# Optimization experiments

Hardware: AMD Instinct MI355X
Metric: run time of the kernel (lower is better)

The kernel has to match this reference:

```python
"""Hybrid autoregressive decoder trunk: DEPTH post-norm (DeepNorm) layers.

Each layer runs four causal token mixers in parallel on the same post-normed
residual stream: an S5 complex-diagonal state-space layer, DeepSeek-V3 style
multi-head latent attention, HGRN2 gated linear recurrence and RetNet retention.
Each branch is projected to D_MODEL, the branches are summed under per-channel
sigmoid gates and passed through one output projection. A dense SwiGLU (even
layers) or a top-2-of-8 SwiGLU mixture of experts (odd layers) follows, together
with a gated per-layer input embedding.

Inputs:  x (BATCH, SEQ, D_MODEL) f32, p (DEPTH, BATCH, SEQ, PLE_DIM) f32,
         positions (BATCH, SEQ) int32, per-layer parameters stacked on axis 0.
Output:  (BATCH, SEQ, D_MODEL).
"""
import math
import jax
import jax.numpy as jnp
from jax import lax

D_MODEL = 1024
BATCH = 8
SEQ = 2048
DEPTH = 4

PLE_DIM = 256
MIX_WIDTH = 256
N_BRANCH = 4
S5_WIDTH = MIX_WIDTH
S5_GROUP = 16
S5_GROUPS = S5_WIDTH // S5_GROUP
S5_STATE = 64
MLA_HEADS = 4
MLA_NOPE = 64
MLA_ROPE = 32
MLA_V = 64
MLA_Q_LORA = 192
MLA_KV_LORA = 128
Q_BLOCK = 128
HG_HEADS = 4
HG_K = 64
HG_V = 64
HG_CHUNK = 16
RET_HEADS = 4
RET_K = 64
RET_V = 64
RET_CHUNK = 64
D_FF = 3584
N_EXPERTS = 8
TOP_K = 2
D_FF_EXPERT = 3584
MOE_BLOCK = 128
N_DENSE = (DEPTH + 1) // 2
N_MOE = DEPTH // 2
ROPE_BASE = 10000.0
EPS = 1e-5
NEG_INF = -1e30
ALPHA = (2 * DEPTH) ** 0.25
BETA = (8 * DEPTH) ** -0.25
IN_SPLITS = (S5_WIDTH, MLA_Q_LORA, MLA_KV_LORA, MLA_ROPE,
             HG_HEADS * HG_K, HG_HEADS * HG_K, HG_HEADS * HG_V, HG_HEADS * HG_V,
             RET_HEADS * RET_K, RET_HEADS * RET_K, RET_HEADS * RET_V, RET_HEADS * RET_V,
             N_BRANCH * D_MODEL)
D_IN = sum(IN_SPLITS)


def layer_norm(x, g, b):
    xf = x.astype(jnp.float32)
    mu = jnp.mean(xf, axis=-1, keepdims=True)
    var = jnp.mean(jnp.square(xf - mu), axis=-1, keepdims=True)
    return ((xf - mu) * lax.rsqrt(var + EPS) * g + b).astype(x.dtype)


def rms_norm(x, g):
    xf = x.astype(jnp.float32)
    return (xf * lax.rsqrt(jnp.mean(xf * xf, axis=-1, keepdims=True) + EPS) * g).astype(x.dtype)


def split_columns(h, sizes):
    out, start = [], 0
    for n in sizes:
        out.append(h[..., start:start + n])
        start += n
    return out


def rope_tables(positions, dim):
    half = dim // 2
    inv_freq = ROPE_BASE ** (-jnp.arange(half, dtype=jnp.float32) / half)
    ang = positions.astype(jnp.float32)[..., None] * inv_freq
    return jnp.cos(ang)[:, :, None, :], jnp.sin(ang)[:, :, None, :]


def apply_rope(x, cos, sin):
    half = x.shape[-1] // 2
    x1, x2 = x[..., :half], x[..., half:]
    return jnp.concatenate([x1 * cos - x2 * sin, x2 * cos + x1 * sin], axis=-1).astype(x.dtype)


def _complex_affine_combine(left, right):
    a1r, a1i, b1r, b1i = left
    a2r, a2i, b2r, b2i = right
    return (a2r * a1r - a2i * a1i, a2r * a1i + a2i * a1r,
            a2r * b1r - a2i * b1i + b2r, a2r * b1i + a2i * b1r + b2i)


def s5_mixer(u, a_re, a_im, log_dt, b_re, b_im, c_re, c_im, d_skip, w_glu):
    f32 = jnp.float32
    bsz, s, _ = u.shape
    uf = u.astype(f32)
    ug = uf.reshape(bsz, s, S5_GROUPS, S5_GROUP)
    dt = jnp.exp(log_dt.astype(f32))[:, None]
    lr, li = a_re.astype(f32), a_im.astype(f32)
    mag = jnp.exp(lr * dt)
    abar_re, abar_im = mag * jnp.cos(li * dt), mag * jnp.sin(li * dt)
    den = lr * lr + li * li
    num_re, num_im = abar_re - 1.0, abar_im
    coef_re = (num_re * lr + num_im * li) / den
    coef_im = (num_im * lr - num_re * li) / den
    br, bi = b_re.astype(f32), b_im.astype(f32)
    bbar_re = coef_re[..., None] * br - coef_im[..., None] * bi
    bbar_im = coef_re[..., None] * bi + coef_im[..., None] * br
    bu_re = jnp.einsum('bsgc,gpc->bsgp', ug, bbar_re)
    bu_im = jnp.einsum('bsgc,gpc->bsgp', ug, bbar_im)
    ar = jnp.broadcast_to(abar_re, bu_re.shape)
    ai = jnp.broadcast_to(abar_im, bu_re.shape)
    _, _, s_re, s_im = lax.associative_scan(_complex_affine_combine, (ar, ai, bu_re, bu_im), axis=1)
    y = (jnp.einsum('bsgp,gcp->bsgc', s_re, c_re.astype(f32))
         - jnp.einsum('bsgp,gcp->bsgc', s_im, c_im.astype(f32)))
    y = y.reshape(bsz, s, S5_WIDTH) + d_skip.astype(f32) * uf
    y = jax.nn.gelu(y)
    return (y * jax.nn.sigmoid(y @ w_glu.astype(f32))).astype(u.dtype)


def causal_mla_attention(q_nope, q_pe, k_nope, k_pe, v):
    bsz, s, h, _ = q_nope.shape
    nb = s // Q_BLOCK
    scale = (MLA_NOPE + MLA_ROPE) ** -0.5
    qn = q_nope.reshape(bsz, nb, Q_BLOCK, h, MLA_NOPE).swapaxes(0, 1)
    qp = q_pe.reshape(bsz, nb, Q_BLOCK, h, MLA_ROPE).swapaxes(0, 1)
    k_idx = jnp.arange(s)

    def one_block(args):
        blk, qn_b, qp_b = args
        sc = (jnp.einsum('bqhd,bkhd->bhqk', qn_b, k_nope)
              + jnp.einsum('bqhr,bkr->bhqk', qp_b, k_pe)).astype(jnp.float32) * scale
        q_idx = blk * Q_BLOCK + jnp.arange(Q_BLOCK)
        sc = jnp.where(k_idx[None, :] <= q_idx[:, None], sc, NEG_INF)
        w = jax.nn.softmax(sc, axis=-1).astype(v.dtype)
        return jnp.einsum('bhqk,bkhd->bqhd', w, v)

    out = lax.map(one_block, (jnp.arange(nb), qn, qp))
    return out.swapaxes(0, 1).reshape(bsz, s, h * MLA_V)


def mla_mixer(c_q, c_kv, k_rope, cos, sin, q_norm_g, kv_norm_g, w_uq, w_ukv):
    bsz, s, _ = c_q.shape
    q = (rms_norm(c_q, q_norm_g) @ w_uq).reshape(bsz, s, MLA_HEADS, MLA_NOPE + MLA_ROPE)
    q_nope, q_pe = q[..., :MLA_NOPE], apply_rope(q[..., MLA_NOPE:], cos, sin)
    kv = (rms_norm(c_kv, kv_norm_g) @ w_ukv).reshape(bsz, s, MLA_HEADS, MLA_NOPE + MLA_V)
    k_nope, v = kv[..., :MLA_NOPE], kv[..., MLA_NOPE:]
    k_pe = apply_rope(k_rope[:, :, None, :], cos, sin)[:, :, 0, :]
    return causal_mla_attention(q_nope, q_pe, k_nope, k_pe, v).astype(c_q.dtype)


def hgrn2_mixer(q, f, i_in, g, lb, norm_g):
    f32 = jnp.float32
    bsz, s, _ = q.shape
    n = s // HG_CHUNK
    lb = lb.astype(f32)
    ff = f.astype(f32)
    log_f = jnp.logaddexp(jnp.log(lb), jnp.log1p(-lb) + jax.nn.log_sigmoid(ff))
    k = (1.0 - lb) * jax.nn.sigmoid(-ff)
    qf = jax.nn.silu(q.astype(f32))

    def chunks(t, d):
        return t.reshape(bsz, n, HG_CHUNK, HG_HEADS, d).transpose(0, 3, 1, 2, 4)

    qc, kc, lfc = chunks(qf, HG_K), chunks(k, HG_K), chunks(log_f, HG_K)
    vc = chunks(i_in.astype(f32), HG_V)
    bcum = jnp.cumsum(lfc, axis=3)
    tri = jnp.tril(jnp.ones((HG_CHUNK, HG_CHUNK), dtype=bool))
    diff = bcum[..., :, None, :] - bcum[..., None, :, :]
    decay = jnp.exp(jnp.where(tri[:, :, None], diff, -jnp.inf))
    attn = jnp.einsum('bhntk,bhnsk,bhntsk->bhnts', qc, kc, decay)
    o_intra = jnp.einsum('bhnts,bhnsv->bhntv', attn, vc)
    b_last = bcum[..., -1:, :]
    kv_chunk = jnp.einsum('bhnck,bhncv->bhnkv', kc * jnp.exp(b_last - bcum), vc)
    chunk_decay = jnp.exp(b_last[..., 0, :])

    def step(state, inp):
        dec, kv = inp
        return dec[..., None] * state + kv, state

    init = jnp.zeros((bsz, HG_HEADS, HG_K, HG_V), f32)
    _, s_prev = lax.scan(step, init, (jnp.moveaxis(chunk_decay, 2, 0), jnp.moveaxis(kv_chunk, 2, 0)))
    s_prev = jnp.moveaxis(s_prev, 0, 2)
    o_inter = jnp.einsum('bhnck,bhnkv->bhncv', qc * jnp.exp(bcum), s_prev)
    o = (o_intra + o_inter).transpose(0, 2, 3, 1, 4).reshape(bsz, s, HG_HEADS, HG_V)
    o = rms_norm(o, norm_g.astype(f32).reshape(HG_HEADS, HG_V)).reshape(bsz, s, HG_HEADS * HG_V)
    return (o * jax.nn.silu(g.astype(f32))).astype(q.dtype)


def retention_mixer(q, k, v, g, cos, sin, gn_g, gn_b):
    f32 = jnp.float32
    bsz, s, _ = q.shape
    n = s // RET_CHUNK
    qh = apply_rope(q.astype(f32).reshape(bsz, s, RET_HEADS, RET_K), cos, sin) * RET_K ** -0.5
    kh = apply_rope(k.astype(f32).reshape(bsz, s, RET_HEADS, RET_K), cos, sin)
    vh = v.astype(f32).reshape(bsz, s, RET_HEADS, RET_V)

    def chunks(t):
        return t.reshape(bsz, n, RET_CHUNK, RET_HEADS, t.shape[-1]).transpose(0, 3, 1, 2, 4)

    qc, kc, vc = chunks(qh), chunks(kh), chunks(vh)
    log_gamma = jnp.log(1.0 - 2.0 ** (-5.0 - jnp.arange(RET_HEADS, dtype=f32)))
    t_idx = jnp.arange(RET_CHUNK, dtype=f32)
    rel = t_idx[:, None] - t_idx[None, :]
    dmat = jnp.where(rel >= 0, jnp.exp(jnp.maximum(rel, 0.0)[None] * log_gamma[:, None, None]), 0.0)
    scores = jnp.einsum('bhntd,bhnsd->bhnts', qc, kc) * dmat[None, :, None]
    o_intra = jnp.einsum('bhnts,bhnsv->bhntv', scores, vc)
    k_decay = jnp.exp((RET_CHUNK - 1 - t_idx)[None, :] * log_gamma[:, None])
    kv_chunk = jnp.einsum('bhnck,bhncv->bhnkv', kc * k_decay[None, :, None, :, None], vc)
    chunk_decay = jnp.exp(RET_CHUNK * log_gamma)[None, :, None, None]

    def step(state, kv):
        return chunk_decay * state + kv, state

    init = jnp.zeros((bsz, RET_HEADS, RET_K, RET_V), f32)
    _, s_prev = lax.scan(step, init, jnp.moveaxis(kv_chunk, 2, 0))
    s_prev = jnp.moveaxis(s_prev, 0, 2)
    q_decay = jnp.exp((t_idx + 1.0)[None, :] * log_gamma[:, None])
    o_inter = jnp.einsum('bhnck,bhnkv->bhncv', qc * q_decay[None, :, None, :, None], s_prev)
    o = (o_intra + o_inter).transpose(0, 2, 3, 1, 4).reshape(bsz, s, RET_HEADS, RET_V)
    o = layer_norm(o, gn_g.astype(f32).reshape(RET_HEADS, RET_V), gn_b.astype(f32).reshape(RET_HEADS, RET_V))
    return (jax.nn.silu(g.astype(f32)) * o.reshape(bsz, s, RET_HEADS * RET_V)).astype(q.dtype)


def swiglu(x, w_gate, w_up, w_down):
    return (jax.nn.silu(x @ w_gate) * (x @ w_up)) @ w_down


def moe_swiglu(x, w_router, w_gate, w_up, w_down):
    bsz, s, d = x.shape
    t = bsz * s
    xf = x.reshape(t, d)
    logits = (xf @ w_router).astype(jnp.float32)
    top_val, top_idx = lax.top_k(logits, TOP_K)
    top_w = jax.nn.softmax(top_val, axis=-1)
    m = t * TOP_K
    e_flat = top_idx.reshape(m)
    tok_flat = jnp.repeat(jnp.arange(t, dtype=jnp.int32), TOP_K)
    w_flat = top_w.reshape(m)
    order = jnp.argsort(e_flat)
    e_sorted = e_flat[order]
    counts = jnp.bincount(e_flat, length=N_EXPERTS)
    padded = (counts + MOE_BLOCK - 1) // MOE_BLOCK * MOE_BLOCK
    pad_end = jnp.cumsum(padded)
    pad_start = pad_end - padded
    start = jnp.cumsum(counts) - counts
    dest = pad_start[e_sorted] + jnp.arange(m) - start[e_sorted]
    n_blk = (m + MOE_BLOCK - 1) // MOE_BLOCK + N_EXPERTS
    p_len = n_blk * MOE_BLOCK
    slot_tok = jnp.full((p_len,), t, jnp.int32).at[dest].set(tok_flat[order])
    slot_w = jnp.zeros((p_len,), jnp.float32).at[dest].set(w_flat[order])
    blk_start = jnp.arange(n_blk) * MOE_BLOCK
    blk_expert = jnp.minimum(jnp.sum(pad_end[None, :] <= blk_start[:, None], axis=1), N_EXPERTS - 1)
    x_pad = jnp.concatenate([xf, jnp.zeros((1, d), xf.dtype)], axis=0)
    xb = x_pad[slot_tok].reshape(n_blk, MOE_BLOCK, d)

    def expert_block(args):
        xe, e = args
        return (jax.nn.silu(xe @ w_gate[e]) * (xe @ w_up[e])) @ w_down[e]

    yb = lax.map(expert_block, (xb, blk_expert)).reshape(p_len, d)
    y = jnp.zeros((t + 1, d), yb.dtype).at[slot_tok].add(yb * slot_w[:, None].astype(yb.dtype))
    return y[:t].reshape(bsz, s, d).astype(x.dtype)


def setup_inputs(seed: int = 0) -> dict:
    key = jax.random.key(seed)
    ks = iter(jax.random.split(key, 40))
    f32 = jnp.float32

    def nrm(shape, scale):
        return jax.random.normal(next(ks), shape, f32) * scale

    def gain(shape):
        return 1.0 + nrm(shape, 0.01)

    x = nrm((BATCH, SEQ, D_MODEL), 1.0)
    p = nrm((DEPTH, BATCH, SEQ, PLE_DIM), 1.0)
    positions = (jax.random.randint(next(ks), (BATCH, 1), 0, 1024, dtype=jnp.int32)
                 + jnp.arange(SEQ, dtype=jnp.int32)[None, :])
    w_in = nrm((DEPTH, D_MODEL, D_IN), D_MODEL ** -0.5)
    s5_a_re = -0.5 + nrm((DEPTH, S5_GROUPS, S5_STATE), 0.01)
    s5_a_im = math.pi * jnp.arange(S5_STATE, dtype=f32) + nrm((DEPTH, S5_GROUPS, S5_STATE), 0.01)
    s5_log_dt = jax.random.uniform(next(ks), (DEPTH, S5_GROUPS), f32, math.log(0.001), math.log(0.1))
    s5_b_re = nrm((DEPTH, S5_GROUPS, S5_STATE, S5_GROUP), (2 * S5_GROUP) ** -0.5)
    s5_b_im = nrm((DEPTH, S5_GROUPS, S5_STATE, S5_GROUP), (2 * S5_GROUP) ** -0.5)
    s5_c_re = nrm((DEPTH, S5_GROUPS, S5_GROUP, S5_STATE), 0.5)
    s5_c_im = nrm((DEPTH, S5_GROUPS, S5_GROUP, S5_STATE), 0.5)
    s5_d = nrm((DEPTH, S5_WIDTH), 1.0)
    s5_w_glu = nrm((DEPTH, S5_WIDTH, S5_WIDTH), S5_WIDTH ** -0.5)
    mla_q_norm = gain((DEPTH, MLA_Q_LORA))
    mla_kv_norm = gain((DEPTH, MLA_KV_LORA))
    mla_w_uq = nrm((DEPTH, MLA_Q_LORA, MLA_HEADS * (MLA_NOPE + MLA_ROPE)), MLA_Q_LORA ** -0.5)
    mla_w_ukv = nrm((DEPTH, MLA_KV_LORA, MLA_HEADS * (MLA_NOPE + MLA_V)), MLA_KV_LORA ** -0.5)
    hg_lb_raw = nrm((DEPTH, HG_HEADS * HG_K), 0.1)
    hg_norm = gain((DEPTH, HG_HEADS * HG_V))
    ret_gn_g = gain((DEPTH, RET_HEADS * RET_V))
    ret_gn_b = nrm((DEPTH, RET_HEADS * RET_V), 0.01)
    w_branch = nrm((DEPTH, N_BRANCH, MIX_WIDTH, D_MODEL), BETA * MIX_WIDTH ** -0.5)
    w_o = nrm((DEPTH, D_MODEL, D_MODEL), BETA * D_MODEL ** -0.5)
    ln1_g = gain((DEPTH, D_MODEL))
    ln1_b = nrm((DEPTH, D_MODEL), 0.01)
    ff_w_gate = nrm((N_DENSE, D_MODEL, D_FF), BETA * D_MODEL ** -0.5)
    ff_w_up = nrm((N_DENSE, D_MODEL, D_FF), BETA * D_MODEL ** -0.5)
    ff_w_down = nrm((N_DENSE, D_FF, D_MODEL), BETA * D_FF ** -0.5)
    moe_router = nrm((N_MOE, D_MODEL, N_EXPERTS), D_MODEL ** -0.5)
    moe_w_gate = nrm((N_MOE, N_EXPERTS, D_MODEL, D_FF_EXPERT), BETA * D_MODEL ** -0.5)
    moe_w_up = nrm((N_MOE, N_EXPERTS, D_MODEL, D_FF_EXPERT), BETA * D_MODEL ** -0.5)
    moe_w_down = nrm((N_MOE, N_EXPERTS, D_FF_EXPERT, D_MODEL), BETA * D_FF_EXPERT ** -0.5)
    ple_w_gate = nrm((DEPTH, D_MODEL, D_MODEL), D_MODEL ** -0.5)
    ple_w_proj = nrm((DEPTH, PLE_DIM, D_MODEL), PLE_DIM ** -0.5)
    ln2_g = gain((DEPTH, D_MODEL))
    ln2_b = nrm((DEPTH, D_MODEL), 0.01)
    return {'x': x, 'p': p, 'positions': positions, 'w_in': w_in,
            's5_a_re': s5_a_re, 's5_a_im': s5_a_im, 's5_log_dt': s5_log_dt,
            's5_b_re': s5_b_re, 's5_b_im': s5_b_im, 's5_c_re': s5_c_re, 's5_c_im': s5_c_im,
            's5_d': s5_d, 's5_w_glu': s5_w_glu,
            'mla_q_norm': mla_q_norm, 'mla_kv_norm': mla_kv_norm, 'mla_w_uq': mla_w_uq, 'mla_w_ukv': mla_w_ukv,
            'hg_lb_raw': hg_lb_raw, 'hg_norm': hg_norm, 'ret_gn_g': ret_gn_g, 'ret_gn_b': ret_gn_b,
            'w_branch': w_branch, 'w_o': w_o, 'ln1_g': ln1_g, 'ln1_b': ln1_b,
            'ff_w_gate': ff_w_gate, 'ff_w_up': ff_w_up, 'ff_w_down': ff_w_down,
            'moe_router': moe_router, 'moe_w_gate': moe_w_gate, 'moe_w_up': moe_w_up, 'moe_w_down': moe_w_down,
            'ple_w_gate': ple_w_gate, 'ple_w_proj': ple_w_proj, 'ln2_g': ln2_g, 'ln2_b': ln2_b}


def reference(x, p, positions, w_in, s5_a_re, s5_a_im, s5_log_dt, s5_b_re, s5_b_im, s5_c_re, s5_c_im,
              s5_d, s5_w_glu, mla_q_norm, mla_kv_norm, mla_w_uq, mla_w_ukv, hg_lb_raw, hg_norm,
              ret_gn_g, ret_gn_b, w_branch, w_o, ln1_g, ln1_b, ff_w_gate, ff_w_up, ff_w_down,
              moe_router, moe_w_gate, moe_w_up, moe_w_down, ple_w_gate, ple_w_proj, ln2_g, ln2_b):
    bsz, s, _ = x.shape
    cos_m, sin_m = rope_tables(positions, MLA_ROPE)
    cos_r, sin_r = rope_tables(positions, RET_K)
    lb_all = jnp.cumsum(jax.nn.softmax(hg_lb_raw.astype(jnp.float32), axis=0), axis=0)
    lb_all = lb_all - lb_all[0]
    for i in range(DEPTH):
        h = x @ w_in[i]
        (u_s5, c_q, c_kv, k_rope, hq, hf, hi, hg, rq, rk, rv, rg, gate_logits) = split_columns(h, IN_SPLITS)
        y_a = s5_mixer(u_s5, s5_a_re[i], s5_a_im[i], s5_log_dt[i], s5_b_re[i], s5_b_im[i],
                       s5_c_re[i], s5_c_im[i], s5_d[i], s5_w_glu[i])
        y_b = mla_mixer(c_q, c_kv, k_rope, cos_m, sin_m, mla_q_norm[i], mla_kv_norm[i], mla_w_uq[i], mla_w_ukv[i])
        y_c = hgrn2_mixer(hq, hf, hi, hg, lb_all[i], hg_norm[i])
        y_d = retention_mixer(rq, rk, rv, rg, cos_r, sin_r, ret_gn_g[i], ret_gn_b[i])
        branches = jnp.einsum('bsnc,ncd->bsnd', jnp.stack([y_a, y_b, y_c, y_d], axis=2), w_branch[i])
        gates = jax.nn.sigmoid(gate_logits.reshape(bsz, s, N_BRANCH, D_MODEL))
        mixed = jnp.sum(gates * branches, axis=2) @ w_o[i]
        x = layer_norm(ALPHA * x + mixed, ln1_g[i], ln1_b[i])
        if i % 2 == 0:
            f = swiglu(x, ff_w_gate[i // 2], ff_w_up[i // 2], ff_w_down[i // 2])
        else:
            f = moe_swiglu(x, moe_router[i // 2], moe_w_gate[i // 2], moe_w_up[i // 2], moe_w_down[i // 2])
        ple = jax.nn.sigmoid(x @ ple_w_gate[i]) * (p[i] @ ple_w_proj[i])
        x = layer_norm(ALPHA * x + f + ple, ln2_g[i], ln2_b[i])
    return x
```

## Files before the change

kernel.hip:

```cpp
#include <hip/hip_runtime.h>
#include <cstdio>
#include <cstdint>

#ifndef MK_N_LAUNCHES
#define MK_N_LAUNCHES 1
#endif
#ifndef DUP_PHASE
#define DUP_PHASE -1
#endif
#define DUP_N 4
#ifndef DUP_VARIANT
#define DUP_VARIANT 0
#endif
#ifndef PHMASK
#define PHMASK 0xFFFF
#endif
#define PHON(k) (((PHMASK) >> (k)) & 1)
#ifndef ITMASK
#define ITMASK 15
#endif

#define LAS __attribute__((address_space(3)))
typedef unsigned short bf16_t;
typedef short bf16x8 __attribute__((ext_vector_type(8)));
typedef float f32x4 __attribute__((ext_vector_type(4)));
typedef float f32x2 __attribute__((ext_vector_type(2)));
typedef unsigned u32x4 __attribute__((ext_vector_type(4)));
typedef unsigned u32x2 __attribute__((ext_vector_type(2)));

constexpr int T = 16384, D = 1024, SEQ = 2048, NBATCH = 8, DEPTH = 4, DFF = 3584, NEXP = 8;
constexpr int HP = 6912;
constexpr int C_US5 = 0, C_CQ = 256, C_CKV = 512, C_KR = 640, C_HQ = 768, C_HF = 1024, C_HI = 1280, C_HG = 1536, C_RQ = 1792, C_RK = 2048, C_RV = 2304, C_RG = 2560, C_GATE = 2816;
constexpr float ALPHA = 1.6817928305074290f;
constexpr float EPS = 1e-5f;
constexpr float QSCALE = 0.10206207261596575f * 1.4426950408889634f;
constexpr int MOE_MAXT = 136;

constexpr size_t MiB = (size_t)1 << 20;
constexpr size_t WS_CTL = 0, CTL_BYTES = 1 * MiB;
constexpr size_t WS_WIN = 1 * MiB, WS_WB = 55 * MiB, WS_WO = 63 * MiB, WS_WPG = 71 * MiB, WS_WPP = 79 * MiB, WS_WFFU = 81 * MiB, WS_WFFD = 109 * MiB;
constexpr size_t WS_WMU = 123 * MiB, WS_WMD = 347 * MiB, WS_WUQ = 459 * MiB, WS_WUKV = 460 * MiB, WS_WGLU = 461 * MiB;
constexpr size_t WS_ROPEM = 462 * MiB, WS_ROPER = 464 * MiB, WS_S5P = 468 * MiB, WS_TOK = 469 * MiB;
constexpr size_t WS_XB = 470 * MiB, WS_PB = 502 * MiB, WS_PP = 534 * MiB, WS_PLE = 566 * MiB, WS_STAGE = 598 * MiB;
constexpr size_t WS_H = WS_STAGE, WS_Y = WS_STAGE + 216 * MiB, WS_S5PRE = WS_STAGE + 248 * MiB, WS_MIXB = WS_STAGE + 256 * MiB, WS_TMP = WS_STAGE + 288 * MiB;
constexpr size_t WS_Q = WS_STAGE + 288 * MiB, WS_K = WS_STAGE + 300 * MiB, WS_VT = WS_STAGE + 312 * MiB, WS_QR = WS_STAGE + 320 * MiB, WS_KR = WS_STAGE + 328 * MiB;
constexpr size_t WS_S5E = WS_STAGE + 336 * MiB, WS_S5C = WS_STAGE + 338 * MiB, WS_HGD = WS_STAGE + 340 * MiB, WS_HGE = WS_STAGE + 341 * MiB, WS_HGI = WS_STAGE + 357 * MiB;
constexpr size_t WS_RTE = WS_STAGE + 373 * MiB, WS_RTI = WS_STAGE + 389 * MiB;
constexpr size_t WS_HFF = WS_STAGE, WS_XG = WS_STAGE, WS_HM = WS_STAGE + 68 * MiB, WS_YM = WS_STAGE + 306 * MiB;
constexpr size_t WS_END = WS_STAGE + 405 * MiB;
constexpr size_t S5P_ABAR = 0, S5P_BM = 64 * 1024, S5P_CM = 384 * 1024, S5P_LB = 704 * 1024;
constexpr size_t TOK_E = 0, TOK_POS = 128 * 1024, TOK_W = 256 * 1024, TOK_SLOT = 384 * 1024;
constexpr int CW_BAR = 4096, CW_MOE = 32768;

constexpr int LDS_BYTES = 160 * 1024;
constexpr int LDS_STAGE = 0;
constexpr int LDS_MISC = 128 * 1024;
constexpr int LDS_CTLW = 160 * 1024 - 64;

__device__ __forceinline__ float bf2f(bf16_t b) { return __uint_as_float(((unsigned)b) << 16); }
__device__ __forceinline__ unsigned cvt_pk_bf16(float lo, float hi) { unsigned r; asm volatile("v_cvt_pk_bf16_f32 %0, %1, %2" : "=v"(r) : "v"(lo), "v"(hi)); return r; }
__device__ __forceinline__ bf16_t f2bf(float f) { return (bf16_t)(cvt_pk_bf16(f, 0.f) & 0xffffu); }
__device__ __forceinline__ float sigmoidf_(float x) { return 1.0f / (1.0f + __expf(-x)); }
__device__ __forceinline__ float siluf_(float x) { return x / (1.0f + __expf(-x)); }
__device__ __forceinline__ float gelu_tanh(float v) { const float z = 0.7978845608028654f * (v + 0.044715f * v * v * v); const float th = 1.0f - 2.0f / (__expf(2.0f * z) + 1.0f); return 0.5f * v * (1.0f + th); }
__device__ __forceinline__ f32x4 mfma16(bf16x8 a, bf16x8 b, f32x4 c) { return __builtin_amdgcn_mfma_f32_16x16x32_bf16(a, b, c, 0, 0, 0); }
union Frag { bf16x8 v; unsigned u[4]; u32x2 d[2]; u32x4 q; unsigned short h[8]; };
#define WSYNC() asm volatile("s_waitcnt lgkmcnt(0)" ::: "memory")
#define VM_WAIT() asm volatile("s_waitcnt vmcnt(0)" ::: "memory")
__device__ __forceinline__ float wave_sum(float v) {
#pragma unroll
    for (int o = 1; o < 64; o <<= 1) v += __shfl_xor(v, o);
    return v;
}

namespace pg8 {
constexpr int BM = 256, BK = 64, HALF = 128, HTB = HALF * BK * 2, STAGE_BYTES = 8 * HTB, NXCD = 8, WGM = 8;
__host__ __device__ __forceinline__ int lds_byte(int r, int c) { const int st = (r >> 4) * 2 + (c >> 5), rr = r & 15, cc = c & 31, ob = rr * 64 + cc * 2; return st * 1024 + (ob ^ (((ob >> 9) & 1) << 5)); }
__host__ __device__ __forceinline__ void stage_rc(int b, int& R, int& C) { const int st = b / 1024, sb = b % 1024, swz = sb ^ (((sb >> 9) & 1) << 5); R = (st >> 1) * 16 + swz / 64; C = (st & 1) * 32 + (swz % 64) / 2; }
__host__ __device__ __forceinline__ int perm32(int rho) { const int n = rho >> 4, i = rho & 15; return 8 * (i >> 2) + 4 * n + (i & 3); }

struct Unit { int pm, pn, ak; };
struct Gemm { const bf16_t* A; const bf16_t* Bt; int lda, ldb, K, flags; };

struct OrderStd {
    int nM, nN, nwg, G, c;
    __device__ void init(int nM_, int nN_, int G_, int c_) { nM = nM_; nN = nN_; nwg = nM * nN; G = G_; c = c_; }
    __device__ bool next(int i, Unit& u) const {
        const long L = (long)i * G + c; if (L >= nwg) return false;
        int wgid = (int)L; { const int q = nwg / NXCD, r = nwg % NXCD, xcd = wgid % NXCD, off = wgid / NXCD; wgid = (xcd < r ? xcd * (q + 1) : r * (q + 1) + (xcd - r) * q) + off; }
        const int nig = WGM * nN, gid = wgid / nig, fm = gid * WGM, gsz = (nM - fm) < WGM ? (nM - fm) : WGM;
        u.pm = fm + ((wgid % nig) % gsz); u.pn = (wgid % nig) / gsz; u.ak = 0; return true;
    }
};
struct OrderLin {
    int c, G, total, nN;
    __device__ bool next(int i, Unit& u) const { if (c < 0) return false; const int L = i * G + c; if (L >= total) return false; u.pm = L / nN; u.pn = L % nN; u.ak = 0; return true; }
};
struct OrderOne {
    int pm, pn; bool has;
    __device__ bool next(int i, Unit& u) const { if (i > 0 || !has) return false; u.pm = pm; u.pn = pn; u.ak = 0; return true; }
};
struct OrderBranch {
    int c, G;
    __device__ bool next(int i, Unit& u) const { const int t = (i >> 2) * G + c, n = i & 3; if (t >= 512) return false; u.pm = t >> 2; u.pn = n * 4 + (t & 3); u.ak = n * 256; return true; }
};
struct OrderMoe {
    int nT, ncol, G, c, t1, t2, t3, t4, t5, t6, t7;
    __device__ bool next(int i, Unit& u) const {
        const long L = (long)i * G + c; if (L >= (long)nT * ncol) return false;
        const int wg = (int)L, nig = WGM * ncol, gid = wg / nig, fm = gid * WGM, gsz = (nT - fm) < WGM ? (nT - fm) : WGM;
        const int pm = fm + ((wg % nig) % gsz), ct = (wg % nig) / gsz;
        const int e = (pm >= t1) + (pm >= t2) + (pm >= t3) + (pm >= t4) + (pm >= t5) + (pm >= t6) + (pm >= t7);
        u.pm = pm; u.pn = e * ncol + ct; u.ak = 0; return true;
    }
};

template <class Epi, class Sched, bool ALIGN_EPI = true, bool SP2 = true>
__device__ __forceinline__ void gemm_phase(LAS unsigned char* lds, const Gemm g, const Sched& S, const Epi& E) {
    int oz_; asm volatile("s_mov_b32 %0, 0" : "=s"(oz_));
    const int tid = threadIdx.x + oz_, wid = __builtin_amdgcn_readfirstlane(tid >> 6), lane = tid & 63, wr = wid >> 2, wc = wid & 3, fr = lane & 15, fq = lane >> 4;
    const int nt = (g.K + oz_) / BK;
    unsigned voffA[2], voffB[2];
#pragma unroll
    for (int i = 0; i < 2; ++i) { int R, C; stage_rc(tid * 16 + i * 8192, R, C); const int Rb = Epi::PERM ? ((R & ~31) + perm32(R & 31)) : R;
        voffA[i] = (unsigned)(R * g.lda + C) * 2u; voffB[i] = (unsigned)(Rb * g.ldb + C) * 2u; }
    const size_t kstep = (size_t)(BK * 2);
    const size_t hstepA = (size_t)HALF * g.lda * 2, hstepB = (size_t)HALF * g.ldb * 2;
    static_assert(!Epi::HALF_M || SP2, "HALF_M needs the SP2 loop");
    const size_t tstepA = Epi::HALF_M ? hstepA : 2 * hstepA, tstepB = 2 * hstepB;
    const size_t hA2 = Epi::HALF_M ? 0 : hstepA;
    const unsigned ldsw = (unsigned)wid * 1024u;
    const int aoff = lds_byte(wr * 64 + fr, fq * 8), boff = lds_byte(wc * 32 + fr, fq * 8);
#define PG8_SA(b, h) (((b) * 2 + (h)) * HTB)
#define PG8_SB(b, h) ((4 + (b) * 2 + (h)) * HTB)
#define PG8_STAGE(bufoff, gbase, voff) do { _Pragma("unroll") for (int _i = 0; _i < 2; ++_i) \
        __builtin_amdgcn_global_load_lds((const unsigned*)((const char*)(gbase) + (voff)[_i]), (LAS unsigned*)(lds + (bufoff) + ldsw + _i * 8192), 16, 0, 0); } while (0)
#define PG8_LDA(dst, b, h) do { _Pragma("unroll") for (int m = 0; m < 4; ++m) _Pragma("unroll") for (int k = 0; k < 2; ++k) dst[m][k] = *(const LAS bf16x8*)(lds + PG8_SA(b, h) + aoff + m * 2048 + k * 1024); } while (0)
#define PG8_LDB(dst, b, h) do { _Pragma("unroll") for (int n = 0; n < 2; ++n) _Pragma("unroll") for (int k = 0; k < 2; ++k) dst[n][k] = *(const LAS bf16x8*)(lds + PG8_SB(b, h) + boff + n * 2048 + k * 1024); } while (0)
#define PG8_MMA(ai, bj, At, Bt) do { __builtin_amdgcn_s_setprio(1); _Pragma("unroll") for (int m = 0; m < 4; ++m) _Pragma("unroll") for (int n = 0; n < 2; ++n) _Pragma("unroll") for (int k = 0; k < 2; ++k) \
        acc[ai][bj][m][n] = __builtin_amdgcn_mfma_f32_16x16x32_bf16(Bt[n][k], At[m][k], acc[ai][bj][m][n], 0, 0, 0); __builtin_amdgcn_s_setprio(0); } while (0)
#define PG8_WAIT_V(n) asm volatile("s_waitcnt vmcnt(" #n ")" ::: "memory")
#define PG8_WAIT_L(n) asm volatile("s_waitcnt lgkmcnt(" #n ")" ::: "memory")
#define PG8_BAR __builtin_amdgcn_s_barrier()
#define PG8_SCHED __builtin_amdgcn_sched_barrier(0)
    Unit cur, nxt; int ui = 0;
    if (!S.next(0, cur)) return;
    f32x4 acc[2][2][4][2];
#pragma unroll
    for (int a = 0; a < 2; ++a)
#pragma unroll
        for (int b = 0; b < 2; ++b)
#pragma unroll
            for (int m = 0; m < 4; ++m)
#pragma unroll
                for (int n = 0; n < 2; ++n) acc[a][b][m][n] = (f32x4){0.f, 0.f, 0.f, 0.f};
    bf16x8 At[4][2], B0[2][2], B1[2][2];
    const char* cA = (const char*)g.A + (size_t)cur.pm * tstepA + (size_t)cur.ak * 2; const char* cB = (const char*)g.Bt + (size_t)cur.pn * tstepB;
    if constexpr (SP2) {
        PG8_STAGE(PG8_SB(0, 0), cB, voffB); PG8_STAGE(PG8_SB(0, 1), cB + hstepB, voffB); PG8_STAGE(PG8_SA(0, 0), cA, voffA); PG8_STAGE(PG8_SA(0, 1), cA + hA2, voffA);
        if (wr == 1) PG8_BAR;
        PG8_WAIT_V(2); PG8_BAR;
        PG8_STAGE(PG8_SB(1, 0), cB + kstep, voffB); PG8_STAGE(PG8_SA(1, 0), cA + kstep, voffA); PG8_STAGE(PG8_SB(1, 1), cB + hstepB + kstep, voffB);
        PG8_WAIT_V(6); PG8_BAR;
    } else {
        PG8_STAGE(PG8_SB(0, 0), cB, voffB); PG8_STAGE(PG8_SA(0, 0), cA, voffA); PG8_STAGE(PG8_SB(0, 1), cB + hstepB, voffB); PG8_STAGE(PG8_SA(0, 1), cA + hstepA, voffA);
        if (wr == 1) PG8_BAR;
        PG8_WAIT_V(4); PG8_BAR;
        PG8_STAGE(PG8_SB(1, 0), cB + kstep, voffB); PG8_STAGE(PG8_SA(1, 0), cA + kstep, voffA); PG8_STAGE(PG8_SB(1, 1), cB + hstepB + kstep, voffB);
        PG8_WAIT_V(6); PG8_BAR;
    }
    for (;;) {
        const bool has_next = S.next(ui + 1, nxt);
        const char* nA = has_next ? (const char*)g.A + (size_t)nxt.pm * tstepA + (size_t)nxt.ak * 2 : cA; const char* nB = has_next ? (const char*)g.Bt + (size_t)nxt.pn * tstepB : cB;
        for (int t = 0; t < nt; t += 2) {
            const bool last = (t == nt - 2);
            const char* a1 = cA + (size_t)(t + 1) * kstep;
            const char* a2 = last ? nA : cA + (size_t)(t + 2) * kstep; const char* b2 = last ? nB : cB + (size_t)(t + 2) * kstep;
            const char* a3 = a2 + kstep; const char* b3 = b2 + kstep;
            if constexpr (SP2) {
            PG8_LDB(B0, 0, 0); PG8_LDB(B1, 0, 1); PG8_SCHED; PG8_LDA(At, 0, 0); PG8_STAGE(PG8_SA(1, 1), a1 + hA2, voffA);
            PG8_WAIT_V(8); PG8_WAIT_L(0); PG8_BAR; PG8_MMA(0, 0, At, B0); PG8_MMA(0, 1, At, B1); PG8_BAR; PG8_SCHED;
            if constexpr (!Epi::HALF_M) PG8_LDA(At, 0, 1); PG8_STAGE(PG8_SB(0, 0), b2, voffB); PG8_STAGE(PG8_SB(0, 1), b2 + hstepB, voffB); PG8_STAGE(PG8_SA(0, 0), a2, voffA);
            PG8_WAIT_V(8); PG8_WAIT_L(0); PG8_BAR; if constexpr (!Epi::HALF_M) { PG8_MMA(1, 0, At, B0); PG8_MMA(1, 1, At, B1); } PG8_BAR; PG8_SCHED;
            PG8_LDB(B0, 1, 0); PG8_LDB(B1, 1, 1); PG8_SCHED; PG8_LDA(At, 1, 0); PG8_STAGE(PG8_SA(0, 1), a2 + hA2, voffA);
            PG8_WAIT_V(8); PG8_WAIT_L(0); PG8_BAR; PG8_MMA(0, 0, At, B0); PG8_MMA(0, 1, At, B1); PG8_BAR; PG8_SCHED;
            if constexpr (!Epi::HALF_M) PG8_LDA(At, 1, 1); PG8_STAGE(PG8_SB(1, 0), b3, voffB); PG8_STAGE(PG8_SB(1, 1), b3 + hstepB, voffB); PG8_STAGE(PG8_SA(1, 0), a3, voffA);
            PG8_WAIT_V(8); PG8_WAIT_L(0); PG8_BAR; if constexpr (!Epi::HALF_M) { PG8_MMA(1, 0, At, B0); PG8_MMA(1, 1, At, B1); } PG8_BAR; PG8_SCHED;
            } else {
            PG8_LDB(B0, 0, 0); PG8_SCHED; PG8_LDA(At, 0, 0); PG8_STAGE(PG8_SA(1, 1), a1 + hstepA, voffA);
            PG8_WAIT_L(8); PG8_BAR; PG8_WAIT_L(0); PG8_MMA(0, 0, At, B0); PG8_BAR; PG8_SCHED;
            PG8_LDB(B1, 0, 1); PG8_STAGE(PG8_SB(0, 0), b2, voffB);
            PG8_BAR; PG8_WAIT_L(0); PG8_MMA(0, 1, At, B1); PG8_BAR;
            PG8_LDA(At, 0, 1); PG8_STAGE(PG8_SA(0, 0), a2, voffA);
            PG8_BAR; PG8_WAIT_L(0); PG8_MMA(1, 0, At, B0); PG8_BAR; PG8_SCHED;
            PG8_STAGE(PG8_SB(0, 1), b2 + hstepB, voffB);
            PG8_WAIT_V(6); PG8_BAR; PG8_MMA(1, 1, At, B1); PG8_BAR;
            PG8_LDB(B0, 1, 0); PG8_SCHED; PG8_LDA(At, 1, 0); PG8_STAGE(PG8_SA(0, 1), a2 + hstepA, voffA);
            PG8_WAIT_L(8); PG8_BAR; PG8_WAIT_L(0); PG8_MMA(0, 0, At, B0); PG8_BAR; PG8_SCHED;
            PG8_LDB(B1, 1, 1); PG8_STAGE(PG8_SB(1, 0), b3, voffB);
            PG8_BAR; PG8_WAIT_L(0); PG8_MMA(0, 1, At, B1); PG8_BAR;
            PG8_LDA(At, 1, 1); PG8_STAGE(PG8_SA(1, 0), a3, voffA);
            PG8_BAR; PG8_WAIT_L(0); PG8_MMA(1, 0, At, B0); PG8_BAR; PG8_SCHED;
            PG8_STAGE(PG8_SB(1, 1), b3 + hstepB, voffB);
            PG8_WAIT_V(6); PG8_BAR; PG8_MMA(1, 1, At, B1); PG8_BAR;
            }
        }
        if constexpr (ALIGN_EPI) { if (wr == 0) PG8_BAR; }
        { int vz_; asm volatile("v_mov_b32 %0, 0" : "=v"(vz_)); if (!(g.flags & 1)) E(acc, cur, wr, wc, fr + vz_, fq); }
        if (!has_next) break;
#pragma unroll
        for (int a = 0; a < (Epi::HALF_M ? 1 : 2); ++a)
#pragma unroll
            for (int b = 0; b < 2; ++b)
#pragma unroll
                for (int m = 0; m < 4; ++m)
#pragma unroll
                    for (int n = 0; n < 2; ++n) acc[a][b][m][n] = (f32x4){0.f, 0.f, 0.f, 0.f};
        cur = nxt; cA = nA; cB = nB; ++ui;
        if constexpr (ALIGN_EPI) { if (wr == 1) PG8_BAR; }
    }
    PG8_WAIT_V(0);
    if constexpr (!ALIGN_EPI) { if (wr == 0) PG8_BAR; }
    PG8_BAR;
#undef PG8_SA
#undef PG8_SB
#undef PG8_STAGE
#undef PG8_LDA
#undef PG8_LDB
#undef PG8_MMA
#undef PG8_WAIT_V
#undef PG8_WAIT_L
#undef PG8_BAR
#undef PG8_SCHED
}

typedef f32x4 Acc[2][2][4][2];
struct EpiBf16 {
    static constexpr bool PERM = true, HALF_M = false;
    bf16_t* O; int ldc; int ncol;
    __device__ __forceinline__ void operator()(const Acc& acc, const Unit& u, int wr, int wc, int fr, int fq) const {
        const int row0 = u.pm * BM + wr * 64 + fr, col0 = (u.pn % ncol) * BM + wc * 32 + 8 * fq;
#pragma unroll
        for (int ai = 0; ai < 2; ++ai)
#pragma unroll
            for (int m = 0; m < 4; ++m) { bf16_t* rowp = O + (size_t)(row0 + ai * HALF + m * 16) * ldc + col0;
#pragma unroll
                for (int bj = 0; bj < 2; ++bj) { const f32x4 v0 = acc[ai][bj][m][0], v1 = acc[ai][bj][m][1];
                    u32x4 w; w.x = cvt_pk_bf16(v0[0], v0[1]); w.y = cvt_pk_bf16(v0[2], v0[3]); w.z = cvt_pk_bf16(v1[0], v1[1]); w.w = cvt_pk_bf16(v1[2], v1[3]);
                    *(u32x4*)(rowp + bj * HALF) = w; } }
    }
};
struct EpiSwiglu {
    static constexpr bool PERM = true, HALF_M = false;
    bf16_t* O; int ldc; int ncol;
    __device__ __forceinline__ void operator()(const Acc& acc, const Unit& u, int wr, int wc, int fr, int fq) const {
        const int row0 = u.pm * BM + wr * 64 + fr, col0 = (u.pn % ncol) * HALF + wc * 32 + 8 * fq;
#pragma unroll
        for (int ai = 0; ai < 2; ++ai)
#pragma unroll
            for (int m = 0; m < 4; ++m) { bf16_t* rowp = O + (size_t)(row0 + ai * HALF + m * 16) * ldc + col0;
                float o[8];
#pragma unroll
                for (int n = 0; n < 2; ++n)
#pragma unroll
                    for (int j = 0; j < 4; ++j) o[n * 4 + j] = siluf_(acc[ai][0][m][n][j]) * acc[ai][1][m][n][j];
                u32x4 w; w.x = cvt_pk_bf16(o[0], o[1]); w.y = cvt_pk_bf16(o[2], o[3]); w.z = cvt_pk_bf16(o[4], o[5]); w.w = cvt_pk_bf16(o[6], o[7]);
                *(u32x4*)rowp = w; }
    }
};
struct EpiSigMul {
    static constexpr bool PERM = true, HALF_M = false;
    bf16_t* O; int ldc; const bf16_t* P; int ldp;
    __device__ __forceinline__ void operator()(const Acc& acc, const Unit& u, int wr, int wc, int fr, int fq) const {
        const int row0 = u.pm * BM + wr * 64 + fr, col0 = u.pn * BM + wc * 32 + 8 * fq;
#pragma unroll
        for (int ai = 0; ai < 2; ++ai)
#pragma unroll
            for (int m = 0; m < 4; ++m) { const size_t r = (size_t)(row0 + ai * HALF + m * 16);
#pragma unroll
                for (int bj = 0; bj < 2; ++bj) { const u32x4 pv = *(const u32x4*)(P + r * ldp + col0 + bj * HALF); const f32x4 v0 = acc[ai][bj][m][0], v1 = acc[ai][bj][m][1];
                    float o[8];
#pragma unroll
                    for (int j = 0; j < 4; ++j) { const unsigned pw = pv[j]; const float plo = __uint_as_float(pw << 16), phi = __uint_as_float(pw & 0xffff0000u);
                        const float a = (j < 2) ? v0[2 * j] : v1[2 * j - 4], b = (j < 2) ? v0[2 * j + 1] : v1[2 * j - 3];
                        o[2 * j] = sigmoidf_(a) * plo; o[2 * j + 1] = sigmoidf_(b) * phi; }
                    u32x4 w; w.x = cvt_pk_bf16(o[0], o[1]); w.y = cvt_pk_bf16(o[2], o[3]); w.z = cvt_pk_bf16(o[4], o[5]); w.w = cvt_pk_bf16(o[6], o[7]);
                    *(u32x4*)(O + r * ldc + col0 + bj * HALF) = w; }
                if (m == 3) asm volatile("" ::: "memory"); }
    }
};
struct EpiBranch {
    static constexpr bool PERM = true, HALF_M = false;
    const bf16_t* Hg; float* tmp; bf16_t* mixb;
    __device__ __forceinline__ void operator()(const Acc& acc, const Unit& u, int wr, int wc, int fr, int fq) const {
        const int n4 = u.pn >> 2, ct = u.pn & 3;
        const int row0 = u.pm * BM + wr * 64 + fr, col0 = ct * BM + wc * 32 + 8 * fq;
#pragma unroll
        for (int ai = 0; ai < 2; ++ai)
#pragma unroll
            for (int m = 0; m < 4; ++m) { const size_t r = (size_t)(row0 + ai * HALF + m * 16);
#pragma unroll
                for (int bj = 0; bj < 2; ++bj) { const int c = col0 + bj * HALF;
                    const u32x4 gv = *(const u32x4*)(Hg + r * HP + n4 * 1024 + c); const f32x4 v0 = acc[ai][bj][m][0], v1 = acc[ai][bj][m][1];
                    float o[8];
#pragma unroll
                    for (int j = 0; j < 4; ++j) { const unsigned gw = gv[j]; const float glo = __uint_as_float(gw << 16), ghi = __uint_as_float(gw & 0xffff0000u);
                        const float a = (j < 2) ? v0[2 * j] : v1[2 * j - 4], b = (j < 2) ? v0[2 * j + 1] : v1[2 * j - 3];
                        o[2 * j] = sigmoidf_(glo) * a; o[2 * j + 1] = sigmoidf_(ghi) * b; }
                    float* tp = tmp + r * 1024 + c;
                    if (n4 > 0) { const f32x4 p0 = *(const f32x4*)tp, p1 = *(const f32x4*)(tp + 4);
#pragma unroll
                        for (int j = 0; j < 4; ++j) { o[j] += p0[j]; o[4 + j] += p1[j]; } }
                    if (n4 < 3) { *(f32x4*)tp = (f32x4){o[0], o[1], o[2], o[3]}; *(f32x4*)(tp + 4) = (f32x4){o[4], o[5], o[6], o[7]}; }
                    else { u32x4 w; w.x = cvt_pk_bf16(o[0], o[1]); w.y = cvt_pk_bf16(o[2], o[3]); w.z = cvt_pk_bf16(o[4], o[5]); w.w = cvt_pk_bf16(o[6], o[7]); *(u32x4*)(mixb + r * 1024 + c) = w; } }
                if (m & 1) asm volatile("" ::: "memory"); }
    }
};
struct EpiBranchH {
    static constexpr bool PERM = true, HALF_M = true;
    const bf16_t* Hg; bf16_t* mixb;
    __device__ __forceinline__ void operator()(Acc& acc, const Unit& u, int wr, int wc, int fr, int fq) const {
        const int n4 = u.pn >> 2, ct = u.pn & 3;
        const int row0 = u.pm * HALF + wr * 64 + fr, col0 = ct * BM + wc * 32 + 8 * fq;
#pragma unroll
        for (int m = 0; m < 4; ++m) { const size_t r = (size_t)(row0 + m * 16);
#pragma unroll
            for (int bj = 0; bj < 2; ++bj) { const int c = col0 + bj * HALF;
                const u32x4 gv = *(const u32x4*)(Hg + r * HP + n4 * 1024 + c);
                f32x4 g0, g1;
                g0[0] = sigmoidf_(__uint_as_float(gv.x << 16)); g0[1] = sigmoidf_(__uint_as_float(gv.x & 0xffff0000u)); g0[2] = sigmoidf_(__uint_as_float(gv.y << 16)); g0[3] = sigmoidf_(__uint_as_float(gv.y & 0xffff0000u));
                g1[0] = sigmoidf_(__uint_as_float(gv.z << 16)); g1[1] = sigmoidf_(__uint_as_float(gv.z & 0xffff0000u)); g1[2] = sigmoidf_(__uint_as_float(gv.w << 16)); g1[3] = sigmoidf_(__uint_as_float(gv.w & 0xffff0000u));
                const f32x4 p0 = g0 * acc[0][bj][m][0], p1 = g1 * acc[0][bj][m][1];
                if (n4 == 0) { acc[1][bj][m][0] = p0; acc[1][bj][m][1] = p1; } else { acc[1][bj][m][0] += p0; acc[1][bj][m][1] += p1; }
                if (n4 == 3) { const f32x4 o0 = acc[1][bj][m][0], o1 = acc[1][bj][m][1]; u32x4 w; w.x = cvt_pk_bf16(o0[0], o0[1]); w.y = cvt_pk_bf16(o0[2], o0[3]); w.z = cvt_pk_bf16(o1[0], o1[1]); w.w = cvt_pk_bf16(o1[2], o1[3]);
                    *(u32x4*)(mixb + r * 1024 + c) = w; } } }
    }
};
struct EpiResid {
    static constexpr bool PERM = false, HALF_M = false;
    const float* base; float* out; const bf16_t* add;
    __device__ __forceinline__ void operator()(const Acc& acc, const Unit& u, int wr, int wc, int fr, int fq) const {
        const int row0 = u.pm * BM + wr * 64 + fr, col0 = u.pn * BM + wc * 32 + 4 * fq;
#pragma unroll
        for (int ai = 0; ai < 2; ++ai)
#pragma unroll
            for (int m = 0; m < 4; ++m) { const size_t off = (size_t)(row0 + ai * HALF + m * 16) * 1024 + col0;
#pragma unroll
                for (int bj = 0; bj < 2; ++bj)
#pragma unroll
                    for (int n = 0; n < 2; ++n) { const size_t o = off + bj * HALF + n * 16; const f32x4 bs = *(const f32x4*)(base + o); f32x4 v = bs * ALPHA + acc[ai][bj][m][n];
                        if (add) { const u32x2 av = *(const u32x2*)(add + o); v[0] += __uint_as_float(av.x << 16); v[1] += __uint_as_float(av.x & 0xffff0000u); v[2] += __uint_as_float(av.y << 16); v[3] += __uint_as_float(av.y & 0xffff0000u); }
                        *(f32x4*)(out + o) = v; }
                if (m & 1) asm volatile("" ::: "memory"); }
    }
};
struct EpiQ {
    static constexpr bool PERM = false, HALF_M = false;
    bf16_t* Qb; const float* ropeM; const LAS float* rs;
    __device__ __forceinline__ void operator()(const Acc& acc, const Unit& u, int wr, int wc, int fr, int fq) const {
#pragma unroll
        for (int bj = 0; bj < 2; ++bj) { const int gb = u.pn * BM + bj * HALF + wc * 32; if (gb >= 384) continue;
            const int hd = gb / 96, part = (gb % 96) / 32;
#pragma unroll
            for (int ai = 0; ai < 2; ++ai)
#pragma unroll
                for (int m = 0; m < 4; ++m) { const int rl = ai * HALF + wr * 64 + m * 16 + fr, t = u.pm * BM + rl, b = t >> 11, s = t & 2047; const float sc = rs[rl] * QSCALE;
                    f32x4 x1 = acc[ai][bj][m][0] * sc, x2 = acc[ai][bj][m][1] * sc;
                    if (part == 2) { const f32x4 cs = *(const f32x4*)(ropeM + (size_t)t * 32 + 4 * fq), sn = *(const f32x4*)(ropeM + (size_t)t * 32 + 16 + 4 * fq);
                        const f32x4 o1 = x1 * cs - x2 * sn, o2 = x2 * cs + x1 * sn; x1 = o1; x2 = o2; }
                    bf16_t* qp = Qb + ((size_t)((b * 4 + hd) * SEQ + s)) * 96 + part * 32 + 4 * fq;
                    u32x2 w1, w2; w1.x = cvt_pk_bf16(x1[0], x1[1]); w1.y = cvt_pk_bf16(x1[2], x1[3]); w2.x = cvt_pk_bf16(x2[0], x2[1]); w2.y = cvt_pk_bf16(x2[2], x2[3]);
                    *(u32x2*)qp = w1; *(u32x2*)(qp + 16) = w2; asm volatile("" ::: "memory"); } }
    }
};
struct EpiKV {
    static constexpr bool PERM = false, HALF_M = false;
    bf16_t* Kb; bf16_t* Vt; const LAS float* rs;
    __device__ __forceinline__ void operator()(const Acc& acc, const Unit& u, int wr, int wc, int fr, int fq) const {
#pragma unroll
        for (int bj = 0; bj < 2; ++bj) { const int gb = u.pn * BM + bj * HALF + wc * 32; const int hd = gb / 128, part = (gb % 128) / 32;
#pragma unroll
            for (int ai = 0; ai < 2; ++ai)
#pragma unroll
                for (int m = 0; m < 4; ++m) { const int rl = ai * HALF + wr * 64 + m * 16 + fr, t = u.pm * BM + rl, b = t >> 11, s = t & 2047; const float sc = rs[rl];
                    const f32x4 x1 = acc[ai][bj][m][0] * sc, x2 = acc[ai][bj][m][1] * sc;
                    if (part < 2) { bf16_t* kp = Kb + ((size_t)((b * 4 + hd) * SEQ + s)) * 96 + part * 32 + 4 * fq;
                        u32x2 w1, w2; w1.x = cvt_pk_bf16(x1[0], x1[1]); w1.y = cvt_pk_bf16(x1[2], x1[3]); w2.x = cvt_pk_bf16(x2[0], x2[1]); w2.y = cvt_pk_bf16(x2[2], x2[3]);
                        *(u32x2*)kp = w1; *(u32x2*)(kp + 16) = w2; }
                    else { bf16_t* vp = Vt + ((size_t)((b * 4 + hd) * 64 + (part - 2) * 32 + 4 * fq)) * SEQ + s;
#pragma unroll
                        for (int j = 0; j < 4; ++j) { vp[(size_t)j * SEQ] = f2bf(x1[j]); vp[(size_t)(16 + j) * SEQ] = f2bf(x2[j]); } }
                    asm volatile("" ::: "memory"); } }
    }
};
}

#define XB_TMO      128
#define XB_XCNT(j)  (256  + 64 * (j))
#define XB_XSUB(j)  (1280 + 64 * (j))
#define XB_XGEN(j)  (2304 + 64 * (j))
#define XB_TOP      3328
#define XB_TOPGEN   3392
#define XCD_BAR_WORDS 3456
#define XB_SPIN_CAP (1u << 18)
__device__ __forceinline__ unsigned xb_ld(unsigned* p)              { return __hip_atomic_load(p, __ATOMIC_RELAXED, __HIP_MEMORY_SCOPE_AGENT); }
__device__ __forceinline__ unsigned xb_add(unsigned* p, unsigned v) { return __hip_atomic_fetch_add(p, v, __ATOMIC_RELAXED, __HIP_MEMORY_SCOPE_AGENT); }
__device__ __forceinline__ unsigned xb_xcc_id() { return (unsigned)__builtin_amdgcn_s_getreg((3 << 11) | 20) & 0xFu; }
#define XB_SPIN(cond, bar) do { unsigned _sp = 0; while (cond) { __builtin_amdgcn_s_sleep(1); \
    if ((++_sp & 255u) == 0u) { if (xb_ld(&(bar)[XB_TMO])) break; if (_sp > XB_SPIN_CAP) { atomicAdd(&(bar)[XB_TMO], 1u); break; } } } } while (0)
struct XcdBarrier { unsigned* bar; unsigned x; volatile LAS unsigned* st; };
__device__ __forceinline__ XcdBarrier xcd_barrier_post(unsigned* bar, volatile LAS unsigned* st) {
    XcdBarrier b; b.bar = bar; b.x = xb_xcc_id(); b.st = st;
    if (threadIdx.x == 0) (void)xb_add(&bar[XB_XCNT(b.x)], 1u);
    return b;
}
__device__ __forceinline__ void xcd_barrier_complete(unsigned* bar, unsigned x, unsigned& nloc, unsigned& nx) {
    const unsigned G = gridDim.x * gridDim.y * gridDim.z;
    unsigned sum, cnt, mine, sp = 0u;
    for (;;) {
        sum = 0u; cnt = 0u; mine = 0u;
#pragma unroll
        for (unsigned j = 0; j < 16; ++j) { const unsigned c = xb_ld(&bar[XB_XCNT(j)]); sum += c; cnt += (c > 0u) ? 1u : 0u; mine = (j == x) ? c : mine; }
        if (sum == G) break;
        __builtin_amdgcn_s_sleep(1);
        if ((++sp & 255u) == 0u) { if (xb_ld(&bar[XB_TMO])) break; if (sp > XB_SPIN_CAP) { atomicAdd(&bar[XB_TMO], 1u); break; } }
    }
    nloc = mine > 0u ? mine : 1u; nx = cnt > 0u ? cnt : 1u;
}
__device__ __forceinline__ void xcd_barrier(const XcdBarrier& b) {
    asm volatile("s_waitcnt vmcnt(0)" ::: "memory");
    __syncthreads();
    if (threadIdx.x == 0) {
        unsigned* bar = b.bar;
        __builtin_amdgcn_s_waitcnt(0);
        unsigned nloc = b.st[0], nx = b.st[1];
        if (nloc == 0u) { xcd_barrier_complete(bar, b.x, nloc, nx); b.st[0] = nloc; b.st[1] = nx; }
        const unsigned old = xb_add(&bar[XB_XSUB(b.x)], 1u);
        const unsigned gen = old / nloc;
        if (old + 1u == (gen + 1u) * nloc) {
            __builtin_amdgcn_fence(__ATOMIC_RELEASE, "agent");
            asm volatile("s_waitcnt vmcnt(0)" ::: "memory");
            const unsigned og = xb_add(&bar[XB_TOP], 1u);
            const unsigned tg = og / nx;
            if (og + 1u == (tg + 1u) * nx) xb_add(&bar[XB_TOPGEN], 1u);
            else XB_SPIN(xb_ld(&bar[XB_TOPGEN]) == tg, bar);
            __builtin_amdgcn_fence(__ATOMIC_ACQUIRE, "agent");
            xb_add(&bar[XB_XGEN(b.x)], 1u);
            asm volatile("s_waitcnt vmcnt(0)" ::: "memory");
        } else {
            XB_SPIN(xb_ld(&bar[XB_XGEN(b.x)]) == gen, bar);
            __builtin_amdgcn_fence(__ATOMIC_ACQUIRE, "agent");
            asm volatile("s_waitcnt vmcnt(0)" ::: "memory");
        }
    }
    __syncthreads();
}

__device__ __forceinline__ int vzero() { int z; asm volatile("v_mov_b32 %0, 0" : "=v"(z)); return z; }
__device__ __forceinline__ int opaque0() { int z; asm volatile("s_mov_b32 %0, 0" : "=s"(z)); return z; }
struct Args { const void* in[36]; float* out; unsigned char* ws; int ph_lo, ph_hi, bar_region, variant; };
struct Frame {
    LAS unsigned char* lds;
    unsigned char* ws;
    const void* const* in;
    float* out;
    int tid, lane, wave, G, bid, gw, NGW;
};
__device__ __forceinline__ Frame reframe(const Frame& F) {
    Frame P = F; const int z = opaque0(), vz = vzero();
    P.ws = F.ws + z; P.out = F.out + z; P.lds = F.lds + z; P.bid = F.bid + z; P.G = F.G + z; P.wave = F.wave + z; P.gw = P.bid * 8 + P.wave; P.NGW = P.G * 8; P.tid = F.tid + vz; P.lane = F.lane + vz;
    return P;
}
#define IN_F(k) ((const float*)F.in[k])
#define WSP(T_, off) ((T_*)(F.ws + (off)))

__device__ __forceinline__ void tr_item(const float* W, int N, bf16_t* WT, int ldd, int drow0, int k0, int n0, const float* kscale, LAS float* scr, int lane) {
#pragma unroll 8
    for (int i = 0; i < 32; ++i) { const int kk = 2 * i + (lane >> 5); scr[kk * 33 + (lane & 31)] = W[(size_t)(k0 + kk) * N + n0 + (lane & 31)]; }
    WSYNC();
    const int c = lane & 7;
    float ks[8];
#pragma unroll
    for (int q = 0; q < 8; ++q) ks[q] = kscale ? kscale[k0 + 8 * c + q] : 1.0f;
#pragma unroll
    for (int j = 0; j < 4; ++j) { const int n = (lane >> 3) + 8 * j; const LAS float* s = scr + (8 * c) * 33 + n;
        u32x4 o; o.x = cvt_pk_bf16(s[0 * 33] * ks[0], s[1 * 33] * ks[1]); o.y = cvt_pk_bf16(s[2 * 33] * ks[2], s[3 * 33] * ks[3]); o.z = cvt_pk_bf16(s[4 * 33] * ks[4], s[5 * 33] * ks[5]); o.w = cvt_pk_bf16(s[6 * 33] * ks[6], s[7 * 33] * ks[7]);
        *(u32x4*)(WT + (size_t)(drow0 + n) * ldd + k0 + 8 * c) = o; }
    WSYNC();
}
__device__ __forceinline__ int win_map(int n) {
    if (n < 448) return n;
    if (n < 576) return C_CKV + (n - 448);
    if (n < 608) return C_KR + (n - 576);
    return C_HQ + (n - 608);
}
template <int MAP>
__device__ __forceinline__ bool tr_job(int& r, const float* W, int batch, int K, int N, bf16_t* dst, size_t dstride, int ldd, const float* kscale, int ksstride, LAS float* scr, int lane) {
    const int nkb = K / 64, nnb = N / 32, per = nkb * nnb, total = per * batch;
    if (r >= total) { r -= total; return false; }
    const int bi = r / per, q = r % per, kb = q / nnb, nb = q % nnb, n0 = nb * 32;
    int drow0;
    if (MAP == 0) drow0 = n0; else if (MAP == 1) drow0 = win_map(n0); else drow0 = (n0 >> 7) * 256 + (n0 & 127) + (MAP == 3 ? 128 : 0);
    tr_item(W + (size_t)bi * K * N, N, dst + (size_t)bi * dstride, ldd, drow0, kb * 64, n0, kscale ? kscale + bi * ksstride : nullptr, scr, lane);
    return true;
}
__device__ __forceinline__ void p0_prologue(const Frame& F) {
    LAS float* scr = (LAS float*)(F.lds + LDS_STAGE + F.wave * 16384);
    const int lane = F.lane;
    constexpr int NITEMS = 4 * 16 * 211 + 4 * 4 * 8 + 4 * 3 * 12 + 4 * 2 * 16 + 16 * 4 * 32 + 4 * 16 * 32 + 2 * 2 * 16 * 112 + 2 * 56 * 32 + 2 * 16 * 16 * 112 + 16 * 56 * 32 + 4 * 16 * 32 + 4 * 4 * 32;
    for (int it = F.gw; it < NITEMS; it += F.NGW) {
        int r = it;
        if (tr_job<2>(r, IN_F(29), 16, 1024, DFF, WSP(bf16_t, WS_WMU), (size_t)7168 * 1024, 1024, nullptr, 0, scr, lane)) continue;
        if (tr_job<3>(r, IN_F(30), 16, 1024, DFF, WSP(bf16_t, WS_WMU), (size_t)7168 * 1024, 1024, nullptr, 0, scr, lane)) continue;
        if (tr_job<0>(r, IN_F(31), 16, DFF, 1024, WSP(bf16_t, WS_WMD), (size_t)1024 * DFF, DFF, nullptr, 0, scr, lane)) continue;
        if (tr_job<1>(r, IN_F(3), 4, 1024, 6752, WSP(bf16_t, WS_WIN), (size_t)HP * 1024, 1024, nullptr, 0, scr, lane)) continue;
        if (tr_job<2>(r, IN_F(25), 2, 1024, DFF, WSP(bf16_t, WS_WFFU), (size_t)7168 * 1024, 1024, nullptr, 0, scr, lane)) continue;
        if (tr_job<3>(r, IN_F(26), 2, 1024, DFF, WSP(bf16_t, WS_WFFU), (size_t)7168 * 1024, 1024, nullptr, 0, scr, lane)) continue;
        if (tr_job<0>(r, IN_F(27), 2, DFF, 1024, WSP(bf16_t, WS_WFFD), (size_t)1024 * DFF, DFF, nullptr, 0, scr, lane)) continue;
        if (tr_job<0>(r, IN_F(21), 16, 256, 1024, WSP(bf16_t, WS_WB), (size_t)1024 * 256, 256, nullptr, 0, scr, lane)) continue;
        if (tr_job<0>(r, IN_F(22), 4, 1024, 1024, WSP(bf16_t, WS_WO), (size_t)1024 * 1024, 1024, nullptr, 0, scr, lane)) continue;
        if (tr_job<0>(r, IN_F(32), 4, 1024, 1024, WSP(bf16_t, WS_WPG), (size_t)1024 * 1024, 1024, nullptr, 0, scr, lane)) continue;
        if (tr_job<0>(r, IN_F(33), 4, 256, 1024, WSP(bf16_t, WS_WPP), (size_t)1024 * 256, 256, nullptr, 0, scr, lane)) continue;
        if (tr_job<0>(r, IN_F(12), 4, 256, 256, WSP(bf16_t, WS_WGLU), (size_t)256 * 256, 256, nullptr, 0, scr, lane)) continue;
        if (tr_job<0>(r, IN_F(15), 4, 192, 384, WSP(bf16_t, WS_WUQ), (size_t)512 * 256, 256, IN_F(13), 192, scr, lane)) continue;
        tr_job<0>(r, IN_F(16), 4, 128, 512, WSP(bf16_t, WS_WUKV), (size_t)512 * 256, 256, IN_F(14), 128, scr, lane);
    }
    const int gt = F.bid * 512 + F.tid, NT_ = F.G * 512;
    { bf16_t* uq = WSP(bf16_t, WS_WUQ); bf16_t* ukv = WSP(bf16_t, WS_WUKV);
      for (int i = gt; i < 4 * 512 * 256; i += NT_) { const int n = (i >> 8) & 511, k = i & 255; if (n >= 384 || k >= 192) uq[i] = 0; if (k >= 128) ukv[i] = 0; }
      bf16_t* win = WSP(bf16_t, WS_WIN);
      for (int i = gt; i < 4 * 160 * 1024; i += NT_) { const int l = i / (160 * 1024), q = i % (160 * 1024), rr = q >> 10, k = q & 1023; const int row = rr < 64 ? 448 + rr : 672 + (rr - 64); win[((size_t)l * HP + row) * 1024 + k] = 0; } }
    { const f32x4* x4 = (const f32x4*)IN_F(0); u32x2* xb = WSP(u32x2, WS_XB);
      for (int i = gt; i < T * D / 4; i += NT_) { const f32x4 v = x4[i]; u32x2 w; w.x = cvt_pk_bf16(v[0], v[1]); w.y = cvt_pk_bf16(v[2], v[3]); xb[i] = w; }
      const f32x4* p4 = (const f32x4*)IN_F(1); u32x2* pb = WSP(u32x2, WS_PB);
      for (int i = gt; i < DEPTH * T * 256 / 4; i += NT_) { const f32x4 v = p4[i]; u32x2 w; w.x = cvt_pk_bf16(v[0], v[1]); w.y = cvt_pk_bf16(v[2], v[3]); pb[i] = w; } }
    { const int* pos = (const int*)F.in[2]; float* rm = WSP(float, WS_ROPEM); float* rr = WSP(float, WS_ROPER);
      for (int i = gt; i < T * 48; i += NT_) { const int t = i / 48, j = i % 48; const bool isM = j < 16; const int jj = isM ? j : j - 16; const float half = isM ? 16.f : 32.f;
          const float inv = exp2f(-(float)jj / half * 13.287712379549449f);
          const float ang = (float)pos[t] * inv;
          const double ad = (double)ang, k2 = __builtin_rint(ad * 0.15915494309189535); const float red = (float)(ad - k2 * 6.283185307179586);
          const float c = __cosf(red), s = __sinf(red);
          if (isM) { rm[t * 32 + jj] = c; rm[t * 32 + 16 + jj] = s; } else { rr[t * 64 + jj] = c; rr[t * 64 + 32 + jj] = s; } } }
    { float* abar = (float*)(F.ws + WS_S5P + S5P_ABAR); bf16_t* Bm = (bf16_t*)(F.ws + WS_S5P + S5P_BM); bf16_t* Cm = (bf16_t*)(F.ws + WS_S5P + S5P_CM);
      for (int i = gt; i < DEPTH * 16 * 64; i += NT_) { const int lg = i >> 6, p = i & 63;
          const float dt = __expf(IN_F(6)[lg]), lr = IN_F(4)[i], li = IN_F(5)[i];
          const float mag = __expf(lr * dt); const double ad = (double)(li * dt), k2 = __builtin_rint(ad * 0.15915494309189535); const float red = (float)(ad - k2 * 6.283185307179586);
          const float are = mag * __cosf(red), aim = mag * __sinf(red);
          abar[i * 2] = are; abar[i * 2 + 1] = aim;
          const float den = lr * lr + li * li, nre = are - 1.0f, nim = aim;
          const float cre = (nre * lr + nim * li) / den, cim = (nim * lr - nre * li) / den;
          const float* br = IN_F(7) + (size_t)i * 16; const float* bi = IN_F(8) + (size_t)i * 16;
#pragma unroll
          for (int c = 0; c < 16; ++c) { Bm[((size_t)lg * 128 + p) * 16 + c] = f2bf(cre * br[c] - cim * bi[c]); Bm[((size_t)lg * 128 + 64 + p) * 16 + c] = f2bf(cre * bi[c] + cim * br[c]); }
#pragma unroll
          for (int c = 0; c < 16; ++c) { Cm[((size_t)lg * 16 + c) * 128 + p] = f2bf(IN_F(9)[((size_t)lg * 16 + c) * 64 + p]); Cm[((size_t)lg * 16 + c) * 128 + 64 + p] = f2bf(-IN_F(10)[((size_t)lg * 16 + c) * 64 + p]); } }
      float* lb = (float*)(F.ws + WS_S5P + S5P_LB);
      for (int i = gt; i < 256; i += NT_) { float r0 = IN_F(17)[i], r1 = IN_F(17)[256 + i], r2 = IN_F(17)[512 + i], r3 = IN_F(17)[768 + i]; const float mx = fmaxf(fmaxf(r0, r1), fmaxf(r2, r3));
          const float e0 = __expf(r0 - mx), e1 = __expf(r1 - mx), e2 = __expf(r2 - mx), e3 = __expf(r3 - mx), s = e0 + e1 + e2 + e3;
          lb[i] = 0.f; lb[256 + i] = e1 / s; lb[512 + i] = (e1 + e2) / s; lb[768 + i] = (e1 + e2 + e3) / s; } }
}

template <bool OUT>
__device__ __forceinline__ void s5_item(const Frame& F, int layer, int idx, LAS unsigned char* scr) {
    const int lane = F.lane + vzero(), r16 = lane & 15, g4 = lane >> 4;
    const int bg = idx >> 5, n = idx & 31, b = bg >> 4, g = bg & 15;
    LAS float* bu = (LAS float*)scr;
    LAS bf16_t* xs = (LAS bf16_t*)(scr + 8448);
    const float* abar = (const float*)(F.ws + WS_S5P + S5P_ABAR) + ((size_t)(layer * 16 + g) * 64 + lane) * 2;
    const float ar = abar[0], ai = abar[1];
    const bf16_t* Bm = (const bf16_t*)(F.ws + WS_S5P + S5P_BM) + (size_t)(layer * 16 + g) * 128 * 16;
    const bf16_t* Cm = (const bf16_t*)(F.ws + WS_S5P + S5P_CM) + (size_t)(layer * 16 + g) * 16 * 128;
    const bf16_t* H = WSP(const bf16_t, WS_H);
    Frag zf; zf.q = (u32x4){0u, 0u, 0u, 0u};
    bf16x8 bfr[8];
#pragma unroll
    for (int nb = 0; nb < 8; ++nb) bfr[nb] = (g4 < 2) ? *(const bf16x8*)(Bm + (nb * 16 + r16) * 16 + 8 * g4) : zf.v;
    bf16x8 cfr[4];
    if (OUT) {
#pragma unroll
        for (int ks = 0; ks < 4; ++ks) cfr[ks] = *(const bf16x8*)(Cm + r16 * 128 + 32 * ks + 8 * g4); }
    float xr = 0.f, xi = 0.f;
    if (OUT) { const float* ci = WSP(const float, WS_S5C) + ((size_t)(bg * 32 + n) * 64 + lane) * 2; xr = ci[0]; xi = ci[1]; }
    const float dsk = OUT ? IN_F(11)[layer * 256 + g * 16 + r16] : 0.f;
    const size_t tok0 = (size_t)b * SEQ + n * 64;
    bf16x8 afr_n = (g4 < 2) ? *(const bf16x8*)(H + (tok0 + r16) * HP + C_US5 + g * 16 + 8 * g4) : zf.v;
    bf16_t un[4] = {0, 0, 0, 0};
    if (OUT) {
#pragma unroll
        for (int r = 0; r < 4; ++r) un[r] = H[(tok0 + 4 * g4 + r) * HP + C_US5 + g * 16 + r16]; }
#pragma unroll 1
    for (int sub = 0; sub < 4; ++sub) {
        const size_t t0 = tok0 + sub * 16;
        const bf16x8 afr = afr_n; bf16_t uc[4];
#pragma unroll
        for (int r = 0; r < 4; ++r) uc[r] = un[r];
        if (sub < 3) { afr_n = (g4 < 2) ? *(const bf16x8*)(H + (t0 + 16 + r16) * HP + C_US5 + g * 16 + 8 * g4) : zf.v;
            if (OUT) {
#pragma unroll
                for (int r = 0; r < 4; ++r) un[r] = H[(t0 + 16 + 4 * g4 + r) * HP + C_US5 + g * 16 + r16]; } }
#pragma unroll
        for (int nb = 0; nb < 8; ++nb) { const f32x4 c = mfma16(afr, bfr[nb], (f32x4){0.f, 0.f, 0.f, 0.f});
#pragma unroll
            for (int r = 0; r < 4; ++r) bu[(4 * g4 + r) * 132 + nb * 16 + r16] = c[r]; }
        WSYNC();
#pragma unroll
        for (int tk = 0; tk < 16; ++tk) { const float bre = bu[tk * 132 + lane], bim = bu[tk * 132 + 64 + lane];
            const float nr = ar * xr - ai * xi + bre, ni = ar * xi + ai * xr + bim; xr = nr; xi = ni;
            if (OUT) { xs[tk * 136 + lane] = f2bf(xr); xs[tk * 136 + 64 + lane] = f2bf(xi); } }
        if (OUT) {
            WSYNC();
            f32x4 y = (f32x4){0.f, 0.f, 0.f, 0.f};
#pragma unroll
            for (int ks = 0; ks < 4; ++ks) { const bf16x8 a = *(const LAS bf16x8*)(xs + r16 * 136 + 32 * ks + 8 * g4); y = mfma16(a, cfr[ks], y); }
            bf16_t* pre = WSP(bf16_t, WS_S5PRE);
#pragma unroll
            for (int r = 0; r < 4; ++r) { const size_t t = t0 + 4 * g4 + r; pre[t * 256 + g * 16 + r16] = f2bf(gelu_tanh(y[r] + dsk * bf2f(uc[r]))); }
        }
        WSYNC();
    }
    if (!OUT) { float* e = WSP(float, WS_S5E) + ((size_t)(bg * 32 + n) * 64 + lane) * 2; e[0] = xr; e[1] = xi; }
}
__device__ __forceinline__ void s5_carry(const Frame& F, int layer) {
    const int gt = F.bid * 512 + F.tid;
    if (gt >= NBATCH * 16 * 64) return;
    const int bg = gt >> 6, p = gt & 63, g = bg & 15;
    const float* abar = (const float*)(F.ws + WS_S5P + S5P_ABAR) + ((size_t)(layer * 16 + g) * 64 + p) * 2;
    float pr = abar[0], pi = abar[1];
#pragma unroll
    for (int i = 0; i < 6; ++i) { const float nr = pr * pr - pi * pi, ni = 2.f * pr * pi; pr = nr; pi = ni; }
    const float* E = WSP(const float, WS_S5E); float* C = WSP(float, WS_S5C);
    float er[32], ei[32];
#pragma unroll
    for (int n = 0; n < 32; ++n) { const size_t o = ((size_t)(bg * 32 + n) * 64 + p) * 2; er[n] = E[o]; ei[n] = E[o + 1]; }
    float cr = 0.f, ci = 0.f;
#pragma unroll
    for (int n = 0; n < 32; ++n) { const float nr = pr * cr - pi * ci + er[n], ni = pr * ci + pi * cr + ei[n]; er[n] = cr; ei[n] = ci; cr = nr; ci = ni; }
#pragma unroll
    for (int n = 0; n < 32; ++n) { const size_t o = ((size_t)(bg * 32 + n) * 64 + p) * 2; C[o] = er[n]; C[o + 1] = ei[n]; }
}

template <bool OUT>
__device__ __forceinline__ void hg_item(const Frame& F, int layer, int idx, LAS unsigned char* scr) {
    const int lane = F.lane + vzero(), r16 = lane & 15, g4 = lane >> 4;
    const int bh = idx >> 5, sc = idx & 31, b = bh >> 2, h = bh & 3;
    LAS bf16_t* Qt = (LAS bf16_t*)scr;
    LAS bf16_t* Kt = (LAS bf16_t*)(scr + 2304);
    LAS bf16_t* Vs = (LAS bf16_t*)(scr + 4608);
    LAS float* dec = (LAS float*)(scr + 6656);
    const bf16_t* H = WSP(const bf16_t, WS_H);
    const float lbv = ((const float*)(F.ws + WS_S5P + S5P_LB))[layer * 256 + h * 64 + lane], oml = 1.0f - lbv;
    f32x4 S[4][4];
    if (OUT) { const float* si = WSP(const float, WS_HGI) + (size_t)(bh * 32 + sc) * 4096;
#pragma unroll
        for (int mb = 0; mb < 4; ++mb)
#pragma unroll
            for (int vb = 0; vb < 4; ++vb)
#pragma unroll
                for (int r = 0; r < 4; ++r) S[mb][vb][r] = si[(16 * mb + 4 * g4 + r) * 64 + 16 * vb + r16];
    } else {
#pragma unroll
        for (int mb = 0; mb < 4; ++mb)
#pragma unroll
            for (int vb = 0; vb < 4; ++vb) S[mb][vb] = (f32x4){0.f, 0.f, 0.f, 0.f};
    }
    float ltot = 0.f;
    const size_t tbase = (size_t)b * SEQ + sc * 64;
    unsigned rf[8], ri[8], rq[8]; u32x2 rg[4];
#define HG_LOAD(t0_) do { _Pragma("unroll") for (int p = 0; p < 8; ++p) { const bf16_t* r0 = H + ((t0_) + 2 * p) * HP + h * 64 + lane; const bf16_t* r1 = r0 + HP; \
            rf[p] = (unsigned)r0[C_HF] | ((unsigned)r1[C_HF] << 16); ri[p] = (unsigned)r0[C_HI] | ((unsigned)r1[C_HI] << 16); if (OUT) rq[p] = (unsigned)r0[C_HQ] | ((unsigned)r1[C_HQ] << 16); } \
        if (OUT) { _Pragma("unroll") for (int vb = 0; vb < 4; ++vb) rg[vb] = *(const u32x2*)(H + ((t0_) + r16) * HP + C_HG + h * 64 + 16 * vb + 4 * g4); } } while (0)
    HG_LOAD(tbase);
#pragma unroll 1
    for (int ch = 0; ch < 4; ++ch) {
        const size_t t0 = tbase + ch * 16;
        float bcum = 0.f;
#pragma unroll
        for (int tk = 0; tk < 16; ++tk) { const unsigned wf = rf[tk >> 1], wi = ri[tk >> 1];
            const float fv = (tk & 1) ? __uint_as_float(wf & 0xffff0000u) : __uint_as_float(wf << 16);
            const float sg = 1.0f / (1.0f + __expf(-fv)); const float forget = lbv + oml * sg; bcum += __logf(forget);
            const float kv_ = oml * (1.0f - sg), e = __expf(fmaxf(bcum, -80.0f));
            Kt[tk * 72 + lane] = f2bf(kv_ * __builtin_amdgcn_rcpf(e));
            if (OUT) { const unsigned wq = rq[tk >> 1]; const float qv = (tk & 1) ? __uint_as_float(wq & 0xffff0000u) : __uint_as_float(wq << 16); Qt[tk * 72 + lane] = f2bf(siluf_(qv) * e); }
            Vs[tk * 64 + lane] = (bf16_t)((tk & 1) ? (wi >> 16) : (wi & 0xffffu)); }
        dec[lane] = __expf(bcum); ltot += bcum;
        u32x2 gcur[4];
        if (OUT) {
#pragma unroll
            for (int vb = 0; vb < 4; ++vb) gcur[vb] = rg[vb]; }
        if (ch < 3) HG_LOAD(t0 + 16);
        WSYNC();
        Frag vfr[4], kfr[4];
#pragma unroll
        for (int vb = 0; vb < 4; ++vb) { vfr[vb].q = (u32x4){0u, 0u, 0u, 0u};
#pragma unroll
            for (int j = 0; j < 4; ++j) vfr[vb].h[j] = Vs[(4 * g4 + j) * 64 + 16 * vb + r16]; }
#pragma unroll
        for (int mb = 0; mb < 4; ++mb) { kfr[mb].q = (u32x4){0u, 0u, 0u, 0u};
#pragma unroll
            for (int j = 0; j < 4; ++j) kfr[mb].h[j] = Kt[(4 * g4 + j) * 72 + 16 * mb + r16]; }
        if (OUT) {
            f32x4 at = (f32x4){0.f, 0.f, 0.f, 0.f};
#pragma unroll
            for (int ks = 0; ks < 2; ++ks) { const bf16x8 a = *(const LAS bf16x8*)(Kt + r16 * 72 + 32 * ks + 8 * g4), bq = *(const LAS bf16x8*)(Qt + r16 * 72 + 32 * ks + 8 * g4); at = mfma16(a, bq, at); }
#pragma unroll
            for (int r = 0; r < 4; ++r) if (4 * g4 + r > r16) at[r] = 0.f;
            Frag pfr; pfr.q = (u32x4){0u, 0u, 0u, 0u}; pfr.u[0] = cvt_pk_bf16(at[0], at[1]); pfr.u[1] = cvt_pk_bf16(at[2], at[3]);
            Frag qfr[2];
#pragma unroll
            for (int ks = 0; ks < 2; ++ks) { qfr[ks].d[0] = *(const LAS u32x2*)(Qt + r16 * 72 + 32 * ks + 4 * g4); qfr[ks].d[1] = *(const LAS u32x2*)(Qt + r16 * 72 + 32 * ks + 16 + 4 * g4); }
            f32x4 o[4]; float ss = 0.f;
#pragma unroll
            for (int vb = 0; vb < 4; ++vb) { f32x4 a = (f32x4){0.f, 0.f, 0.f, 0.f};
#pragma unroll
                for (int ks = 0; ks < 2; ++ks) { Frag sf; sf.u[0] = cvt_pk_bf16(S[2 * ks][vb][0], S[2 * ks][vb][1]); sf.u[1] = cvt_pk_bf16(S[2 * ks][vb][2], S[2 * ks][vb][3]);
                    sf.u[2] = cvt_pk_bf16(S[2 * ks + 1][vb][0], S[2 * ks + 1][vb][1]); sf.u[3] = cvt_pk_bf16(S[2 * ks + 1][vb][2], S[2 * ks + 1][vb][3]); a = mfma16(sf.v, qfr[ks].v, a); }
                a = mfma16(vfr[vb].v, pfr.v, a); o[vb] = a; ss += a[0] * a[0] + a[1] * a[1] + a[2] * a[2] + a[3] * a[3]; }
            ss += __shfl_xor(ss, 16); ss += __shfl_xor(ss, 32);
            const float rs = rsqrtf(ss * (1.0f / 64.0f) + EPS);
            const size_t t = t0 + r16; bf16_t* Y = WSP(bf16_t, WS_Y);
#pragma unroll
            for (int vb = 0; vb < 4; ++vb) { const int vi0 = h * 64 + 16 * vb + 4 * g4; const u32x2 gv = gcur[vb]; const f32x4 ng = *(const f32x4*)(IN_F(18) + layer * 256 + vi0);
                const float g0 = __uint_as_float(gv.x << 16), g1 = __uint_as_float(gv.x & 0xffff0000u), g2 = __uint_as_float(gv.y << 16), g3 = __uint_as_float(gv.y & 0xffff0000u);
                u32x2 w; w.x = cvt_pk_bf16(o[vb][0] * rs * ng[0] * siluf_(g0), o[vb][1] * rs * ng[1] * siluf_(g1)); w.y = cvt_pk_bf16(o[vb][2] * rs * ng[2] * siluf_(g2), o[vb][3] * rs * ng[3] * siluf_(g3));
                *(u32x2*)(Y + t * 1024 + 512 + vi0) = w; }
        }
#pragma unroll
        for (int mb = 0; mb < 4; ++mb) { const f32x4 dv = *(const LAS f32x4*)(dec + 16 * mb + 4 * g4);
#pragma unroll
            for (int vb = 0; vb < 4; ++vb) S[mb][vb] = mfma16(kfr[mb].v, vfr[vb].v, S[mb][vb]) * dv; }
        WSYNC();
    }
#undef HG_LOAD
    if (!OUT) { float* se = WSP(float, WS_HGE) + (size_t)(bh * 32 + sc) * 4096;
#pragma unroll
        for (int mb = 0; mb < 4; ++mb)
#pragma unroll
            for (int vb = 0; vb < 4; ++vb)
#pragma unroll
                for (int r = 0; r < 4; ++r) se[(16 * mb + 4 * g4 + r) * 64 + 16 * vb + r16] = S[mb][vb][r];
        WSP(float, WS_HGD)[(size_t)(bh * 32 + sc) * 64 + lane] = __expf(ltot); }
}
__device__ __forceinline__ void hg_carry(const Frame& F) {
    const int gt = F.bid * 512 + F.tid; if (gt >= 32 * 4096) return;
    const int bh = gt >> 12, kv = gt & 4095, k = kv >> 6;
    const float* E = WSP(const float, WS_HGE); const float* Dt = WSP(const float, WS_HGD); float* I = WSP(float, WS_HGI);
    float e[32], d[32];
#pragma unroll
    for (int sc = 0; sc < 32; ++sc) { e[sc] = E[(size_t)(bh * 32 + sc) * 4096 + kv]; d[sc] = Dt[(size_t)(bh * 32 + sc) * 64 + k]; }
    float s = 0.f;
#pragma unroll
    for (int sc = 0; sc < 32; ++sc) { const float nx = d[sc] * s + e[sc]; e[sc] = s; s = nx; }
#pragma unroll
    for (int sc = 0; sc < 32; ++sc) I[(size_t)(bh * 32 + sc) * 4096 + kv] = e[sc];
}

__device__ __forceinline__ float ret_l2g(int h) { return __log2f(1.0f - exp2f(-5.0f - (float)h)); }
__device__ __forceinline__ void ret_item1(const Frame& F, int idx, LAS unsigned char* scr) {
    const int lane = F.lane + vzero(), r16 = lane & 15, g4 = lane >> 4;
    const int bh = idx >> 5, n = idx & 31, b = bh >> 2, h = bh & 3;
    LAS bf16_t* Kd = (LAS bf16_t*)scr;
    LAS bf16_t* Vs = (LAS bf16_t*)(scr + 8192);
    const bf16_t* H = WSP(const bf16_t, WS_H); const float* rope = WSP(const float, WS_ROPER);
    bf16_t* QR = WSP(bf16_t, WS_QR); bf16_t* KR = WSP(bf16_t, WS_KR);
    const float l2g = ret_l2g(h);
    const size_t t0 = (size_t)b * SEQ + n * 64;
#pragma unroll 1
    for (int tb = 0; tb < 4; ++tb) {
        bf16_t kx[16], qx[16], vx[16]; float cs[16], sn[16];
#pragma unroll
        for (int j = 0; j < 16; ++j) { const size_t t = t0 + tb * 16 + j; const bf16_t* row = H + t * HP + h * 64 + lane; kx[j] = row[C_RK]; qx[j] = row[C_RQ]; vx[j] = row[C_RV]; cs[j] = rope[t * 64 + (lane & 31)]; sn[j] = rope[t * 64 + 32 + (lane & 31)]; }
#pragma unroll
        for (int j = 0; j < 16; ++j) { const int tk = tb * 16 + j; const size_t t = t0 + tk;
            const float kf_ = bf2f(kx[j]), qf_ = bf2f(qx[j]); const float kp = __shfl_xor(kf_, 32), qp = __shfl_xor(qf_, 32);
            const float kh = lane < 32 ? kf_ * cs[j] - kp * sn[j] : kf_ * cs[j] + kp * sn[j], qh = (lane < 32 ? qf_ * cs[j] - qp * sn[j] : qf_ * cs[j] + qp * sn[j]) * 0.125f;
            KR[t * 256 + h * 64 + lane] = f2bf(kh); QR[t * 256 + h * 64 + lane] = f2bf(qh);
            Kd[tk * 64 + lane] = f2bf(kh * exp2f((float)(63 - tk) * l2g)); Vs[tk * 64 + lane] = vx[j]; }
    }
    WSYNC();
    Frag vfr[4][2];
#pragma unroll
    for (int vb = 0; vb < 4; ++vb)
#pragma unroll
        for (int ks = 0; ks < 2; ++ks)
#pragma unroll
            for (int j = 0; j < 8; ++j) vfr[vb][ks].h[j] = Vs[(32 * ks + 8 * g4 + j) * 64 + 16 * vb + r16];
    float* E = WSP(float, WS_RTE) + (size_t)(bh * 32 + n) * 4096;
#pragma unroll
    for (int mb = 0; mb < 4; ++mb) { Frag kf[2];
#pragma unroll
        for (int ks = 0; ks < 2; ++ks)
#pragma unroll
            for (int j = 0; j < 8; ++j) kf[ks].h[j] = Kd[(32 * ks + 8 * g4 + j) * 64 + 16 * mb + r16];
#pragma unroll
        for (int vb = 0; vb < 4; ++vb) { f32x4 a = (f32x4){0.f, 0.f, 0.f, 0.f};
#pragma unroll
            for (int ks = 0; ks < 2; ++ks) a = mfma16(kf[ks].v, vfr[vb][ks].v, a);
            *(f32x4*)(E + (16 * vb + r16) * 64 + 16 * mb + 4 * g4) = a; } }
    WSYNC();
}
__device__ __forceinline__ void ret_carry(const Frame& F) {
    const int gt = F.bid * 512 + F.tid; if (gt >= 32 * 4096) return;
    const int bh = gt >> 12, vk = gt & 4095, h = bh & 3;
    const float g64 = exp2f(64.0f * ret_l2g(h));
    const float* E = WSP(const float, WS_RTE); float* I = WSP(float, WS_RTI);
    float e[32];
#pragma unroll
    for (int n = 0; n < 32; ++n) e[n] = E[(size_t)(bh * 32 + n) * 4096 + vk];
    float s = 0.f;
#pragma unroll
    for (int n = 0; n < 32; ++n) { const float nx = g64 * s + e[n]; e[n] = s; s = nx; }
#pragma unroll
    for (int n = 0; n < 32; ++n) I[(size_t)(bh * 32 + n) * 4096 + vk] = e[n];
}
__device__ __forceinline__ void ret_item3(const Frame& F, int layer, int idx, LAS unsigned char* scr) {
    const int lane = F.lane + vzero(), r16 = lane & 15, g4 = lane >> 4;
    const int bh = idx >> 5, n = idx & 31, b = bh >> 2, h = bh & 3;
    LAS bf16_t* Vs = (LAS bf16_t*)scr;
    const bf16_t* H = WSP(const bf16_t, WS_H); const bf16_t* QR = WSP(const bf16_t, WS_QR); const bf16_t* KR = WSP(const bf16_t, WS_KR);
    const float l2g = ret_l2g(h);
    const size_t t0 = (size_t)b * SEQ + n * 64;
#pragma unroll
    for (int tk = 0; tk < 64; ++tk) Vs[tk * 64 + lane] = H[(t0 + tk) * HP + C_RV + h * 64 + lane];
    Frag sfr[4][2];
    { const float* si = WSP(const float, WS_RTI) + (size_t)(bh * 32 + n) * 4096;
#pragma unroll
      for (int vb = 0; vb < 4; ++vb)
#pragma unroll
        for (int ks = 0; ks < 2; ++ks) { const f32x4 a = *(const f32x4*)(si + (16 * vb + r16) * 64 + 32 * ks + 8 * g4), c = *(const f32x4*)(si + (16 * vb + r16) * 64 + 32 * ks + 8 * g4 + 4);
            sfr[vb][ks].u[0] = cvt_pk_bf16(a[0], a[1]); sfr[vb][ks].u[1] = cvt_pk_bf16(a[2], a[3]); sfr[vb][ks].u[2] = cvt_pk_bf16(c[0], c[1]); sfr[vb][ks].u[3] = cvt_pk_bf16(c[2], c[3]); } }
    bf16_t* Y = WSP(bf16_t, WS_Y);
    bf16x8 kfa[4][2], qfa[4][2]; u32x2 gva[4][4];
#pragma unroll
    for (int sb = 0; sb < 4; ++sb)
#pragma unroll
        for (int ks = 0; ks < 2; ++ks) { kfa[sb][ks] = *(const bf16x8*)(KR + (t0 + 16 * sb + r16) * 256 + h * 64 + 32 * ks + 8 * g4); qfa[sb][ks] = *(const bf16x8*)(QR + (t0 + 16 * sb + r16) * 256 + h * 64 + 32 * ks + 8 * g4); }
#pragma unroll
    for (int tb = 0; tb < 4; ++tb)
#pragma unroll
        for (int vb = 0; vb < 4; ++vb) gva[tb][vb] = *(const u32x2*)(H + (t0 + 16 * tb + r16) * HP + C_RG + h * 64 + 16 * vb + 4 * g4);
    WSYNC();
    Frag vfr[4][2];
#pragma unroll
    for (int vb = 0; vb < 4; ++vb)
#pragma unroll
        for (int ks = 0; ks < 2; ++ks)
#pragma unroll
            for (int j = 0; j < 8; ++j) vfr[vb][ks].h[j] = Vs[(32 * ks + 16 * (j >> 2) + 4 * g4 + (j & 3)) * 64 + 16 * vb + r16];
#pragma unroll
    for (int tb = 0; tb < 4; ++tb) {
        const int tl = 16 * tb + r16; const size_t t = t0 + tl;
        Frag pfr[2]; pfr[0].q = (u32x4){0u, 0u, 0u, 0u}; pfr[1].q = (u32x4){0u, 0u, 0u, 0u};
#pragma unroll
        for (int sb = 0; sb < 4; ++sb) { if (sb > tb) continue;
            f32x4 sc = (f32x4){0.f, 0.f, 0.f, 0.f};
#pragma unroll
            for (int ks = 0; ks < 2; ++ks) sc = mfma16(kfa[sb][ks], qfa[tb][ks], sc);
#pragma unroll
            for (int r = 0; r < 4; ++r) { const int rel = tl - (16 * sb + 4 * g4 + r); sc[r] = rel >= 0 ? sc[r] * exp2f((float)rel * l2g) : 0.f; }
            pfr[sb >> 1].u[(sb & 1) * 2] = cvt_pk_bf16(sc[0], sc[1]); pfr[sb >> 1].u[(sb & 1) * 2 + 1] = cvt_pk_bf16(sc[2], sc[3]); }
        const float qd = exp2f((float)(tl + 1) * l2g);
        f32x4 o[4]; float s1 = 0.f;
#pragma unroll
        for (int vb = 0; vb < 4; ++vb) { f32x4 a = (f32x4){0.f, 0.f, 0.f, 0.f};
#pragma unroll
            for (int ks = 0; ks < 2; ++ks) a = mfma16(sfr[vb][ks].v, qfa[tb][ks], a);
            a = a * qd;
            a = mfma16(vfr[vb][0].v, pfr[0].v, a);
            if (tb >= 2) a = mfma16(vfr[vb][1].v, pfr[1].v, a);
            o[vb] = a; s1 += (a[0] + a[1]) + (a[2] + a[3]); }
        s1 += __shfl_xor(s1, 16); s1 += __shfl_xor(s1, 32);
        const float mean = s1 * (1.0f / 64.0f); float s2 = 0.f;
#pragma unroll
        for (int vb = 0; vb < 4; ++vb) { const f32x4 d = o[vb] - mean; s2 += d[0] * d[0] + d[1] * d[1] + d[2] * d[2] + d[3] * d[3]; }
        s2 += __shfl_xor(s2, 16); s2 += __shfl_xor(s2, 32);
        const float rstd = rsqrtf(s2 * (1.0f / 64.0f) + EPS);
#pragma unroll
        for (int vb = 0; vb < 4; ++vb) { const int vi0 = h * 64 + 16 * vb + 4 * g4; const u32x2 gv = gva[tb][vb];
            const f32x4 gg = *(const f32x4*)(IN_F(19) + layer * 256 + vi0), gb = *(const f32x4*)(IN_F(20) + layer * 256 + vi0);
            const float g0 = __uint_as_float(gv.x << 16), g1 = __uint_as_float(gv.x & 0xffff0000u), g2 = __uint_as_float(gv.y << 16), g3 = __uint_as_float(gv.y & 0xffff0000u);
            u32x2 w; w.x = cvt_pk_bf16(((o[vb][0] - mean) * rstd * gg[0] + gb[0]) * siluf_(g0), ((o[vb][1] - mean) * rstd * gg[1] + gb[1]) * siluf_(g1));
            w.y = cvt_pk_bf16(((o[vb][2] - mean) * rstd * gg[2] + gb[2]) * siluf_(g2), ((o[vb][3] - mean) * rstd * gg[3] + gb[3]) * siluf_(g3));
            *(u32x2*)(Y + t * 1024 + 768 + vi0) = w; }
    }
    WSYNC();
}

__device__ __forceinline__ void attn_unit(const Frame& F, int bh, int qt) {
    const int vz = vzero(); const int lane = F.lane + vz, r16 = lane & 15, g4 = lane >> 4, w = F.wave, tid = F.tid + vz;
    LAS bf16_t* Kt = (LAS bf16_t*)(F.lds + LDS_STAGE);
    LAS bf16_t* Vl = (LAS bf16_t*)(F.lds + LDS_STAGE + 13312);
    const bf16_t* Qb = WSP(const bf16_t, WS_Q) + (size_t)bh * SEQ * 96; const bf16_t* Kb = WSP(const bf16_t, WS_K) + (size_t)bh * SEQ * 96; const bf16_t* Vt = WSP(const bf16_t, WS_VT) + (size_t)bh * 64 * SEQ;
    const int q0 = qt * 128, qrow = q0 + 16 * w + r16;
    bf16x8 qfr[3];
#pragma unroll
    for (int ks = 0; ks < 3; ++ks) qfr[ks] = *(const bf16x8*)(Qb + (size_t)qrow * 96 + 32 * ks + 8 * g4);
    float mrun = -1e30f, lrun = 0.f;
    f32x4 O[4];
#pragma unroll
    for (int db = 0; db < 4; ++db) O[db] = (f32x4){0.f, 0.f, 0.f, 0.f};
    const int nkt = 2 * qt + 2;
    const int kkey0 = tid / 12, kpart0 = tid % 12, kkey1 = (tid + 512) / 12, kpart1 = (tid + 512) % 12; const bool k1 = tid < 256;
    const int vdv = tid >> 3, vpart = tid & 7;
    u32x4 rk0, rk1, rv;
    rk1 = (u32x4){0u, 0u, 0u, 0u};
    rk0 = *(const u32x4*)(Kb + (size_t)kkey0 * 96 + kpart0 * 8); if (k1) rk1 = *(const u32x4*)(Kb + (size_t)kkey1 * 96 + kpart1 * 8);
    rv = *(const u32x4*)(Vt + (size_t)vdv * SEQ + vpart * 8);
#pragma unroll 1
    for (int kt = 0; kt < nkt; ++kt) {
        __syncthreads();
        *(LAS u32x4*)(Kt + kkey0 * 104 + kpart0 * 8) = rk0; if (k1) *(LAS u32x4*)(Kt + kkey1 * 104 + kpart1 * 8) = rk1;
        *(LAS u32x4*)(Vl + vdv * 72 + vpart * 8) = rv;
        __syncthreads();
        if (kt + 1 < nkt) { const size_t kb = (size_t)(kt + 1) * 64;
            rk0 = *(const u32x4*)(Kb + (kb + kkey0) * 96 + kpart0 * 8); if (k1) rk1 = *(const u32x4*)(Kb + (kb + kkey1) * 96 + kpart1 * 8);
            rv = *(const u32x4*)(Vt + (size_t)vdv * SEQ + kb + vpart * 8); }
        f32x4 sc[4]; float mx = -1e30f;
#pragma unroll
        for (int kb = 0; kb < 4; ++kb) { f32x4 s = (f32x4){0.f, 0.f, 0.f, 0.f};
#pragma unroll
            for (int ks = 0; ks < 3; ++ks) { const bf16x8 a = *(const LAS bf16x8*)(Kt + (16 * kb + r16) * 104 + 32 * ks + 8 * g4); s = mfma16(a, qfr[ks], s); }
            if (kt >= 2 * qt) {
#pragma unroll
                for (int r = 0; r < 4; ++r) if (kt * 64 + 16 * kb + 4 * g4 + r > qrow) s[r] = -1e30f; }
            sc[kb] = s; mx = fmaxf(mx, fmaxf(fmaxf(s[0], s[1]), fmaxf(s[2], s[3]))); }
        mx = fmaxf(mx, __shfl_xor(mx, 16)); mx = fmaxf(mx, __shfl_xor(mx, 32));
        const float mnew = fmaxf(mrun, mx), alpha = exp2f(mrun - mnew); mrun = mnew;
        float ls = 0.f;
#pragma unroll
        for (int kb = 0; kb < 4; ++kb)
#pragma unroll
            for (int r = 0; r < 4; ++r) { const float p = exp2f(sc[kb][r] - mnew); sc[kb][r] = p; ls += p; }
        lrun = lrun * alpha + ls;
        Frag pf[2];
#pragma unroll
        for (int ks = 0; ks < 2; ++ks) { pf[ks].u[0] = cvt_pk_bf16(sc[2 * ks][0], sc[2 * ks][1]); pf[ks].u[1] = cvt_pk_bf16(sc[2 * ks][2], sc[2 * ks][3]); pf[ks].u[2] = cvt_pk_bf16(sc[2 * ks + 1][0], sc[2 * ks + 1][1]); pf[ks].u[3] = cvt_pk_bf16(sc[2 * ks + 1][2], sc[2 * ks + 1][3]); }
#pragma unroll
        for (int db = 0; db < 4; ++db) { f32x4 o = O[db] * alpha;
#pragma unroll
            for (int ks = 0; ks < 2; ++ks) { Frag vf; vf.d[0] = *(const LAS u32x2*)(Vl + (16 * db + r16) * 72 + 32 * ks + 4 * g4); vf.d[1] = *(const LAS u32x2*)(Vl + (16 * db + r16) * 72 + 32 * ks + 16 + 4 * g4); o = mfma16(vf.v, pf[ks].v, o); }
            O[db] = o; }
    }
    lrun += __shfl_xor(lrun, 16); lrun += __shfl_xor(lrun, 32);
    const float inv = 1.0f / lrun;
    const int b = bh >> 2, h = bh & 3; bf16_t* Y = WSP(bf16_t, WS_Y) + ((size_t)b * SEQ + qrow) * 1024 + 256 + h * 64;
#pragma unroll
    for (int db = 0; db < 4; ++db) { u32x2 wv; wv.x = cvt_pk_bf16(O[db][0] * inv, O[db][1] * inv); wv.y = cvt_pk_bf16(O[db][2] * inv, O[db][3] * inv); *(u32x2*)(Y + 16 * db + 4 * g4) = wv; }
}

__device__ __forceinline__ void ln_row_write(f32x4 (&v)[4], const float* g, const float* bta, float* of, bf16_t* ob, int lane) {
    float s = 0.f;
#pragma unroll
    for (int j = 0; j < 4; ++j) s += (v[j][0] + v[j][1]) + (v[j][2] + v[j][3]);
    const float mean = wave_sum(s) * (1.0f / 1024.0f); float s2 = 0.f;
#pragma unroll
    for (int j = 0; j < 4; ++j) { v[j] = v[j] - mean; s2 += (v[j][0] * v[j][0] + v[j][1] * v[j][1]) + (v[j][2] * v[j][2] + v[j][3] * v[j][3]); }
    const float rstd = rsqrtf(wave_sum(s2) * (1.0f / 1024.0f) + EPS);
#pragma unroll
    for (int j = 0; j < 4; ++j) { const f32x4 gg = *(const f32x4*)(g + 4 * lane + 256 * j), bb = *(const f32x4*)(bta + 4 * lane + 256 * j); v[j] = v[j] * rstd * gg + bb;
        *(f32x4*)(of + 4 * lane + 256 * j) = v[j]; u32x2 w; w.x = cvt_pk_bf16(v[j][0], v[j][1]); w.y = cvt_pk_bf16(v[j][2], v[j][3]); *(u32x2*)(ob + 4 * lane + 256 * j) = w; }
}
template <bool MOE>
__device__ __forceinline__ void ln1_phase(const Frame& F, int layer) {
    const int lane = F.lane; bf16_t* XB = WSP(bf16_t, WS_XB);
    LAS int* lcnt = (LAS int*)(F.lds + LDS_MISC);
    LAS int* rinfo = (LAS int*)(F.lds + LDS_MISC + 64);
    LAS float* rw = (LAS float*)(F.lds + LDS_MISC + 64 + 4096);
    if (MOE) { if (F.tid < 16) lcnt[F.tid] = 0; __syncthreads(); }
    const int rows_per_blk = T / F.G;
    const float* wr_ = MOE ? IN_F(28) + (size_t)(layer >> 1) * 1024 * 8 : nullptr;
    f32x4 nv[4];
    if (F.wave < rows_per_blk) { const float* x0 = F.out + (size_t)(F.bid * rows_per_blk + F.wave) * 1024;
#pragma unroll
        for (int j = 0; j < 4; ++j) nv[j] = *(const f32x4*)(x0 + 4 * lane + 256 * j); }
    for (int lr = F.wave; lr < rows_per_blk; lr += 8) { const int t = F.bid * rows_per_blk + lr;
        float* xr = F.out + (size_t)t * 1024; f32x4 v[4];
#pragma unroll
        for (int j = 0; j < 4; ++j) v[j] = nv[j];
        if (lr + 8 < rows_per_blk) {
#pragma unroll
            for (int j = 0; j < 4; ++j) nv[j] = *(const f32x4*)(xr + 8 * 1024 + 4 * lane + 256 * j); }
        ln_row_write(v, IN_F(23) + layer * 1024, IN_F(24) + layer * 1024, xr, XB + (size_t)t * 1024, lane);
        if (MOE) {
            float lg[8];
#pragma unroll
            for (int e = 0; e < 8; ++e) lg[e] = 0.f;
#pragma unroll
            for (int j = 0; j < 4; ++j)
#pragma unroll
                for (int q = 0; q < 4; ++q) { const float xv = v[j][q]; const float* wrow = wr_ + (size_t)(4 * lane + 256 * j + q) * 8; const f32x4 w0 = *(const f32x4*)wrow, w1 = *(const f32x4*)(wrow + 4);
                    lg[0] += xv * w0[0]; lg[1] += xv * w0[1]; lg[2] += xv * w0[2]; lg[3] += xv * w0[3]; lg[4] += xv * w1[0]; lg[5] += xv * w1[1]; lg[6] += xv * w1[2]; lg[7] += xv * w1[3]; }
#pragma unroll
            for (int e = 0; e < 8; ++e) lg[e] = wave_sum(lg[e]);
            int e0 = 0; float v0 = lg[0];
#pragma unroll
            for (int e = 1; e < 8; ++e) if (lg[e] > v0) { v0 = lg[e]; e0 = e; }
            int e1 = -1; float v1 = -3.0e38f;
#pragma unroll
            for (int e = 0; e < 8; ++e) if (e != e0 && lg[e] > v1) { v1 = lg[e]; e1 = e; }
            if (lane == 0) { const float w0 = 1.0f / (1.0f + __expf(v1 - v0)); const int p0 = __hip_atomic_fetch_add(&lcnt[e0], 1, __ATOMIC_RELAXED, __HIP_MEMORY_SCOPE_WORKGROUP), p1 = __hip_atomic_fetch_add(&lcnt[e1], 1, __ATOMIC_RELAXED, __HIP_MEMORY_SCOPE_WORKGROUP);
                rinfo[lr * 4 + 0] = e0; rinfo[lr * 4 + 1] = e1; rinfo[lr * 4 + 2] = p0; rinfo[lr * 4 + 3] = p1; rw[lr * 2] = w0; rw[lr * 2 + 1] = 1.0f - w0; }
        }
    }
    if (MOE) {
        __syncthreads();
        unsigned* gcnt = WSP(unsigned, WS_CTL) + CW_MOE + (layer >> 1) * 64;
        if (F.tid < 8) lcnt[8 + F.tid] = (int)__hip_atomic_fetch_add(gcnt + F.tid, (unsigned)lcnt[F.tid], __ATOMIC_RELAXED, __HIP_MEMORY_SCOPE_AGENT);
        __syncthreads();
        int* te = (int*)(F.ws + WS_TOK + TOK_E); int* tp = (int*)(F.ws + WS_TOK + TOK_POS); float* tw = (float*)(F.ws + WS_TOK + TOK_W);
        for (int i = F.tid; i < rows_per_blk * 2; i += 512) { const int lr = i >> 1, k = i & 1, t = F.bid * rows_per_blk + lr; const int e = rinfo[lr * 4 + k];
            te[t * 2 + k] = e; tp[t * 2 + k] = lcnt[8 + e] + rinfo[lr * 4 + 2 + k]; tw[t * 2 + k] = rw[lr * 2 + k]; }
    }
}
struct MoeOff { int ts0, ts1, ts2, ts3, ts4, ts5, ts6, ts7, ts8; };
__device__ __forceinline__ MoeOff moe_offsets(const Frame& F, int layer, int* cnt_out  ) {
    const unsigned* gcnt = WSP(const unsigned, WS_CTL) + CW_MOE + (layer >> 1) * 64;
    MoeOff o; int c[8];
#pragma unroll
    for (int e = 0; e < 8; ++e) c[e] = (int)__hip_atomic_load(gcnt + e, __ATOMIC_RELAXED, __HIP_MEMORY_SCOPE_AGENT);
    o.ts0 = 0; o.ts1 = o.ts0 + ((c[0] + 255) >> 8); o.ts2 = o.ts1 + ((c[1] + 255) >> 8); o.ts3 = o.ts2 + ((c[2] + 255) >> 8); o.ts4 = o.ts3 + ((c[3] + 255) >> 8);
    o.ts5 = o.ts4 + ((c[4] + 255) >> 8); o.ts6 = o.ts5 + ((c[5] + 255) >> 8); o.ts7 = o.ts6 + ((c[6] + 255) >> 8); o.ts8 = o.ts7 + ((c[7] + 255) >> 8);
    if (cnt_out) {
#pragma unroll
        for (int e = 0; e < 8; ++e) cnt_out[e] = c[e]; }
    return o;
}
__device__ __forceinline__ int moe_ts(const MoeOff& o, int e) { return e == 0 ? o.ts0 : e == 1 ? o.ts1 : e == 2 ? o.ts2 : e == 3 ? o.ts3 : e == 4 ? o.ts4 : e == 5 ? o.ts5 : e == 6 ? o.ts6 : o.ts7; }
__device__ __forceinline__ void moe_gather(const Frame& F, int layer) {
    int cnt[8]; const MoeOff o = moe_offsets(F, layer, cnt);
    const int lane = F.lane; const bf16_t* XB = WSP(const bf16_t, WS_XB); bf16_t* XG = WSP(bf16_t, WS_XG);
    const int* te = (const int*)(F.ws + WS_TOK + TOK_E); const int* tp = (const int*)(F.ws + WS_TOK + TOK_POS); int* tsl = (int*)(F.ws + WS_TOK + TOK_SLOT);
    for (int i0 = F.gw * 4; i0 < T * 2; i0 += F.NGW * 4) {
        int ee[4], pp[4]; u32x4 a[4], c[4];
#pragma unroll
        for (int q = 0; q < 4; ++q) { ee[q] = te[i0 + q]; pp[q] = tp[i0 + q]; const u32x4* src = (const u32x4*)(XB + (size_t)((i0 + q) >> 1) * 1024); a[q] = src[lane]; c[q] = src[64 + lane]; }
#pragma unroll
        for (int q = 0; q < 4; ++q) { const int slot = moe_ts(o, ee[q]) * 256 + pp[q]; u32x4* dst = (u32x4*)(XG + (size_t)slot * 1024); dst[lane] = a[q]; dst[64 + lane] = c[q]; if (lane == 0) tsl[i0 + q] = slot; }
    }
    int npad_pre = 0;
#pragma unroll
    for (int e = 0; e < 8; ++e) { const int start = moe_ts(o, e) * 256 + cnt[e], end = (e == 7 ? o.ts8 : moe_ts(o, e + 1)) * 256, np = end - start;
        for (int i = F.gw; i < np; i += F.NGW) { u32x4* dst = (u32x4*)(XG + (size_t)(start + i) * 1024); dst[lane] = (u32x4){0u, 0u, 0u, 0u}; dst[64 + lane] = (u32x4){0u, 0u, 0u, 0u}; }
        npad_pre += np; }
    (void)npad_pre;
}
template <bool MOE>
__device__ __forceinline__ void ln2_phase(const Frame& F, int layer) {
    const int lane = F.lane; bf16_t* XB = WSP(bf16_t, WS_XB);
    const bf16_t* YM = WSP(const bf16_t, WS_YM); const bf16_t* PLE = WSP(const bf16_t, WS_PLE);
    const int* tsl = (const int*)(F.ws + WS_TOK + TOK_SLOT); const float* tw = (const float*)(F.ws + WS_TOK + TOK_W);
    f32x4 nx[4]; u32x2 na[4], nc[4], np_[4]; float nw0 = 0.f, nw1 = 0.f;
#define LN2_LOAD(t_) do { const int tt_ = (t_); const float* xr_ = F.out + (size_t)tt_ * 1024; \
        _Pragma("unroll") for (int j = 0; j < 4; ++j) nx[j] = *(const f32x4*)(xr_ + 4 * lane + 256 * j); \
        if (MOE) { const int s0_ = tsl[tt_ * 2], s1_ = tsl[tt_ * 2 + 1]; nw0 = tw[tt_ * 2]; nw1 = tw[tt_ * 2 + 1]; \
            _Pragma("unroll") for (int j = 0; j < 4; ++j) { na[j] = *(const u32x2*)(YM + (size_t)s0_ * 1024 + 4 * lane + 256 * j); nc[j] = *(const u32x2*)(YM + (size_t)s1_ * 1024 + 4 * lane + 256 * j); np_[j] = *(const u32x2*)(PLE + (size_t)tt_ * 1024 + 4 * lane + 256 * j); } } } while (0)
    if (F.gw < T) LN2_LOAD(F.gw);
    for (int t = F.gw; t < T; t += F.NGW) { float* xr = F.out + (size_t)t * 1024; f32x4 v[4];
#pragma unroll
        for (int j = 0; j < 4; ++j) v[j] = nx[j];
        if (MOE) { const float w0 = nw0, w1 = nw1;
#pragma unroll
            for (int j = 0; j < 4; ++j) { const u32x2 a = na[j], c = nc[j], p = np_[j];
                f32x4 f;
                f[0] = w0 * __uint_as_float(a.x << 16) + w1 * __uint_as_float(c.x << 16) + __uint_as_float(p.x << 16);
                f[1] = w0 * __uint_as_float(a.x & 0xffff0000u) + w1 * __uint_as_float(c.x & 0xffff0000u) + __uint_as_float(p.x & 0xffff0000u);
                f[2] = w0 * __uint_as_float(a.y << 16) + w1 * __uint_as_float(c.y << 16) + __uint_as_float(p.y << 16);
                f[3] = w0 * __uint_as_float(a.y & 0xffff0000u) + w1 * __uint_as_float(c.y & 0xffff0000u) + __uint_as_float(p.y & 0xffff0000u);
                v[j] = v[j] * ALPHA + f; } }
        if (t + F.NGW < T) LN2_LOAD(t + F.NGW);
        ln_row_write(v, IN_F(34) + layer * 1024, IN_F(35) + layer * 1024, xr, XB + (size_t)t * 1024, lane);
    }
#undef LN2_LOAD
}

constexpr int PH_PER_LAYER = 12, N_PHASES = 1 + DEPTH * PH_PER_LAYER;
__global__ void __launch_bounds__(512, 2) hybrid_fwd(Args args) {
    extern __shared__ __attribute__((aligned(16))) unsigned char lds_raw[];
    Frame F0;
    F0.lds = (LAS unsigned char*)lds_raw; F0.ws = args.ws; F0.in = args.in; F0.out = args.out;
    F0.tid = threadIdx.x; F0.lane = F0.tid & 63; F0.wave = __builtin_amdgcn_readfirstlane(F0.tid >> 6); F0.G = gridDim.x; F0.bid = blockIdx.x; F0.gw = F0.bid * 8 + F0.wave; F0.NGW = F0.G * 8;
    volatile LAS unsigned* ctlw = (volatile LAS unsigned*)(F0.lds + LDS_CTLW);
    if (F0.tid < 16) ctlw[F0.tid] = 0u;
    __syncthreads();
    const int lo = args.ph_lo, hi = args.ph_hi; const int VAR = args.variant;
    XcdBarrier bar; bar.bar = (unsigned*)(F0.ws + WS_CTL) + CW_BAR + args.bar_region * XCD_BAR_WORDS; bar.x = 0; bar.st = ctlw;
    if (hi - lo > 1) bar = xcd_barrier_post((unsigned*)(F0.ws + WS_CTL) + CW_BAR + args.bar_region * XCD_BAR_WORDS, ctlw);
#define IN_PH(k) (lo <= (k) && (k) < hi)
#define SEAM(k) do { if ((k) + 1 < hi) { XcdBarrier bb_ = bar; bb_.bar = bar.bar + opaque0(); xcd_barrier(bb_); } } while (0)

    if (PHON(12) && IN_PH(0)) { const Frame F = reframe(F0); p0_prologue(F); SEAM(0); }

    for (int layer = 0; layer < DEPTH; ++layer) {
        const int pb = 1 + layer * PH_PER_LAYER;
        const bool moe = (layer & 1) != 0;
        if (PHON(0) && IN_PH(pb + 0)) { const Frame F = reframe(F0); const int L = layer + opaque0(); LAS unsigned char* stage = F.lds + LDS_STAGE; LAS unsigned char* wscr = F.lds + LDS_STAGE + F.wave * 16384; (void)wscr; (void)stage;
            { pg8::Gemm g{WSP(const bf16_t, WS_XB), WSP(const bf16_t, WS_WIN) + (size_t)L * HP * 1024, 1024, 1024, 1024, VAR};
              pg8::OrderStd S; S.init(T / 256, HP / 256, F.G, F.bid); pg8::EpiBf16 E{WSP(bf16_t, WS_H), HP, HP / 256};
              pg8::gemm_phase(stage, g, S, E); }
            { const int L2 = L + opaque0(); pg8::Gemm g{WSP(const bf16_t, WS_PB) + (size_t)L2 * T * 256, WSP(const bf16_t, WS_WPP) + (size_t)L2 * 1024 * 256, 256, 256, 256, VAR};
              const int nshort = F.G - (1728 % F.G); pg8::OrderLin S{(F.G == 256) ? F.bid - 192 : F.bid, (F.G == 256) ? 64 : F.G, 256, 4}; (void)nshort;
              pg8::EpiBf16 E{WSP(bf16_t, WS_PP), 1024, 4};
              pg8::gemm_phase(stage, g, S, E); }
            SEAM(pb + 0);
        }
        if (PHON(1) && IN_PH(pb + 1)) { const Frame F = reframe(F0); const int L = layer + opaque0(); LAS unsigned char* stage = F.lds + LDS_STAGE; LAS unsigned char* wscr = F.lds + LDS_STAGE + F.wave * 16384; (void)wscr; (void)stage;
            const bf16_t* H = WSP(const bf16_t, WS_H);
            LAS float* rs = (LAS float*)(F.lds + LDS_MISC);
            if (!(VAR & 16)) { const int vb = F.bid;
                const int pm = vb >> 2, kind = (vb >> 1) & 1, pn = vb & 1;
                __syncthreads();
                { const int lr = F.tid >> 1, hf = F.tid & 1; const int nper = kind ? 64 : 96;
                  const u32x4* src = (const u32x4*)(H + (size_t)(pm * 256 + lr) * HP + (kind ? C_CKV : C_CQ) + hf * nper);
                  u32x4 v[12];
#pragma unroll
                  for (int q = 0; q < 12; ++q) v[q] = (q < 8 || kind == 0) ? src[q] : (u32x4){0u, 0u, 0u, 0u};
                  float ss = 0.f;
#pragma unroll
                  for (int q = 0; q < 12; ++q)
#pragma unroll
                      for (int j = 0; j < 4; ++j) { const float lo = __uint_as_float(v[q][j] << 16), hi = __uint_as_float(v[q][j] & 0xffff0000u); ss += lo * lo + hi * hi; }
                  ss += __shfl_xor(ss, 1);
                  if (hf == 0) rs[lr] = rsqrtf(ss / (kind ? 128.0f : 192.0f) + EPS); }
                __syncthreads();
                if (kind == 0) { pg8::Gemm g{H + C_CQ, WSP(const bf16_t, WS_WUQ) + (size_t)L * 512 * 256, HP, 256, 256, VAR}; pg8::OrderOne S{pm, pn, true};
                    pg8::EpiQ E{WSP(bf16_t, WS_Q), WSP(const float, WS_ROPEM), rs}; pg8::gemm_phase(stage, g, S, E); }
                else { pg8::Gemm g{H + C_CKV, WSP(const bf16_t, WS_WUKV) + (size_t)L * 512 * 256, HP, 256, 256, VAR}; pg8::OrderOne S{pm, pn, true};
                    pg8::EpiKV E{WSP(bf16_t, WS_K), WSP(bf16_t, WS_VT), rs}; pg8::gemm_phase(stage, g, S, E);
                    if (pn == 0) { const float* rope = WSP(const float, WS_ROPEM); bf16_t* Kb = WSP(bf16_t, WS_K);
#pragma unroll
                        for (int i8 = 0; i8 < 8; ++i8) { const int i = F.tid + i8 * 512; const int lr = i >> 4, j = i & 15, t = pm * 256 + lr, b = t >> 11, s = t & 2047;
                            const float x1 = bf2f(H[(size_t)t * HP + C_KR + j]), x2 = bf2f(H[(size_t)t * HP + C_KR + 16 + j]), c = rope[t * 32 + j], sn = rope[t * 32 + 16 + j];
                            const bf16_t o1 = f2bf(x1 * c - x2 * sn), o2 = f2bf(x2 * c + x1 * sn);
#pragma unroll
                            for (int hd = 0; hd < 4; ++hd) { bf16_t* kp = Kb + ((size_t)((b * 4 + hd) * SEQ + s)) * 96; kp[64 + j] = o1; kp[80 + j] = o2; } } } }
            }
            __syncthreads();
            for (int it = F.gw; it < 1024 + 1024 + 4096; it += F.NGW) {
                if (it < 1024) { if (!(VAR & 2)) hg_item<false>(F, L, it, wscr); }
                else if (it < 2048) { if (!(VAR & 4)) ret_item1(F, it - 1024, wscr); }
                else { if (!(VAR & 8)) s5_item<false>(F, L, it - 2048, wscr); }
            }
            SEAM(pb + 1);
        }
        if (PHON(2) && IN_PH(pb + 2)) { const Frame F = reframe(F0); const int L = layer + opaque0(); LAS unsigned char* stage = F.lds + LDS_STAGE; LAS unsigned char* wscr = F.lds + LDS_STAGE + F.wave * 16384; (void)wscr; (void)stage; s5_carry(F, L); hg_carry(F); ret_carry(F); SEAM(pb + 2); }
        if (PHON(3) && IN_PH(pb + 3)) { const Frame F = reframe(F0); const int L = layer + opaque0(); LAS unsigned char* stage = F.lds + LDS_STAGE; LAS unsigned char* wscr = F.lds + LDS_STAGE + F.wave * 16384; (void)wscr; (void)stage;
            if (!(VAR & 16)) { const int vb = F.bid; const int bh = vb >> 3, j = vb & 7; attn_unit(F, bh, 15 - j); attn_unit(F, bh, j); }
            __syncthreads();
            for (int it = F.gw; it < 1024 + 1024 + 4096; it += F.NGW) {
                if (it < 1024) { if (!(VAR & 2)) hg_item<true>(F, L, it, wscr); }
                else if (it < 2048) { if (!(VAR & 4)) ret_item3(F, L, it - 1024, wscr); }
                else { if (!(VAR & 8)) s5_item<true>(F, L, it - 2048, wscr); }
            }
            SEAM(pb + 3);
        }
        if (PHON(4) && IN_PH(pb + 4)) { const Frame F = reframe(F0); const int L = layer + opaque0(); LAS unsigned char* stage = F.lds + LDS_STAGE; LAS unsigned char* wscr = F.lds + LDS_STAGE + F.wave * 16384; (void)wscr; (void)stage;
            pg8::Gemm g{WSP(const bf16_t, WS_S5PRE), WSP(const bf16_t, WS_WGLU) + (size_t)L * 256 * 256, 256, 256, 256, VAR};
            pg8::OrderLin S{F.bid, F.G, 64, 1}; pg8::EpiSigMul E{WSP(bf16_t, WS_Y), 1024, WSP(const bf16_t, WS_S5PRE), 256};
            pg8::gemm_phase(stage, g, S, E);
            SEAM(pb + 4);
        }
        if (PHON(5) && IN_PH(pb + 5)) { const Frame F = reframe(F0); const int L = layer + opaque0(); LAS unsigned char* stage = F.lds + LDS_STAGE; LAS unsigned char* wscr = F.lds + LDS_STAGE + F.wave * 16384; (void)wscr; (void)stage;
            pg8::Gemm g{WSP(const bf16_t, WS_Y), WSP(const bf16_t, WS_WB) + (size_t)L * 4 * 1024 * 256, 1024, 256, 256, VAR};
            pg8::OrderBranch S{F.bid, F.G}; pg8::EpiBranchH E{WSP(const bf16_t, WS_H) + C_GATE, WSP(bf16_t, WS_MIXB)};
            pg8::gemm_phase(stage, g, S, E);
            SEAM(pb + 5);
        }
        if (PHON(6) && IN_PH(pb + 6)) { const Frame F = reframe(F0); const int L = layer + opaque0(); LAS unsigned char* stage = F.lds + LDS_STAGE; LAS unsigned char* wscr = F.lds + LDS_STAGE + F.wave * 16384; (void)wscr; (void)stage;
            pg8::Gemm g{WSP(const bf16_t, WS_MIXB), WSP(const bf16_t, WS_WO) + (size_t)L * 1024 * 1024, 1024, 1024, 1024, VAR};
            pg8::OrderStd S; S.init(T / 256, 4, F.G, F.bid); pg8::EpiResid E{L == 0 ? IN_F(0) : (const float*)F.out, F.out, nullptr};
            pg8::gemm_phase(stage, g, S, E);
            SEAM(pb + 6);
        }
        if (PHON(7) && IN_PH(pb + 7)) { const Frame F = reframe(F0); const int L = layer + opaque0(); LAS unsigned char* stage = F.lds + LDS_STAGE; LAS unsigned char* wscr = F.lds + LDS_STAGE + F.wave * 16384; (void)wscr; (void)stage; if (moe) ln1_phase<true>(F, L); else ln1_phase<false>(F, L); SEAM(pb + 7); }
        if (!moe) {
            if (PHON(8) && IN_PH(pb + 8)) { const Frame F = reframe(F0); const int L = layer + opaque0(); LAS unsigned char* stage = F.lds + LDS_STAGE; LAS unsigned char* wscr = F.lds + LDS_STAGE + F.wave * 16384; (void)wscr; (void)stage;
                { pg8::Gemm g{WSP(const bf16_t, WS_XB), WSP(const bf16_t, WS_WFFU) + (size_t)(L >> 1) * 7168 * 1024, 1024, 1024, 1024, VAR};
                  pg8::OrderStd S; S.init(T / 256, 28, F.G, F.bid); pg8::EpiSwiglu E{WSP(bf16_t, WS_HFF), DFF, 28};
                  pg8::gemm_phase(stage, g, S, E); }
                { const int L2 = L + opaque0(); pg8::Gemm g{WSP(const bf16_t, WS_XB), WSP(const bf16_t, WS_WPG) + (size_t)L2 * 1024 * 1024, 1024, 1024, 1024, VAR};
                  pg8::OrderStd S; S.init(T / 256, 4, F.G, F.bid); pg8::EpiSigMul E{WSP(bf16_t, WS_PLE), 1024, WSP(const bf16_t, WS_PP), 1024};
                  pg8::gemm_phase(stage, g, S, E); }
                SEAM(pb + 8);
            }
            if (PHON(9) && IN_PH(pb + 9)) { const Frame F = reframe(F0); const int L = layer + opaque0(); LAS unsigned char* stage = F.lds + LDS_STAGE; LAS unsigned char* wscr = F.lds + LDS_STAGE + F.wave * 16384; (void)wscr; (void)stage;
                pg8::Gemm g{WSP(const bf16_t, WS_HFF), WSP(const bf16_t, WS_WFFD) + (size_t)(L >> 1) * 1024 * DFF, DFF, DFF, DFF, VAR};
                pg8::OrderStd S; S.init(T / 256, 4, F.G, F.bid); pg8::EpiResid E{(const float*)F.out, F.out, WSP(const bf16_t, WS_PLE)};
                pg8::gemm_phase(stage, g, S, E);
                SEAM(pb + 9);
            }
            if (PHON(10) && IN_PH(pb + 10)) { const Frame F = reframe(F0); const int L = layer + opaque0(); LAS unsigned char* stage = F.lds + LDS_STAGE; LAS unsigned char* wscr = F.lds + LDS_STAGE + F.wave * 16384; (void)wscr; (void)stage; ln2_phase<false>(F, L); if (hi > pb + 12) { XcdBarrier bb_ = bar; bb_.bar = bar.bar + opaque0(); xcd_barrier(bb_); } }
        } else {
            if (PHON(8) && IN_PH(pb + 8)) { const Frame F = reframe(F0); const int L = layer + opaque0(); LAS unsigned char* stage = F.lds + LDS_STAGE; LAS unsigned char* wscr = F.lds + LDS_STAGE + F.wave * 16384; (void)wscr; (void)stage;
                moe_gather(F, L);
                { const int L2 = L + opaque0(); pg8::Gemm g{WSP(const bf16_t, WS_XB), WSP(const bf16_t, WS_WPG) + (size_t)L2 * 1024 * 1024, 1024, 1024, 1024, VAR};
                  pg8::OrderStd S; S.init(T / 256, 4, F.G, F.bid); pg8::EpiSigMul E{WSP(bf16_t, WS_PLE), 1024, WSP(const bf16_t, WS_PP), 1024};
                  pg8::gemm_phase(stage, g, S, E); }
                SEAM(pb + 8);
            }
            if (PHON(9) && IN_PH(pb + 9)) { const Frame F = reframe(F0); const int L = layer + opaque0(); LAS unsigned char* stage = F.lds + LDS_STAGE; LAS unsigned char* wscr = F.lds + LDS_STAGE + F.wave * 16384; (void)wscr; (void)stage;
                const MoeOff o = moe_offsets(F, L, nullptr);
                pg8::Gemm g{WSP(const bf16_t, WS_XG), WSP(const bf16_t, WS_WMU) + (size_t)(L >> 1) * 8 * 7168 * 1024, 1024, 1024, 1024, VAR};
                pg8::OrderMoe S{o.ts8, 28, F.G, F.bid, o.ts1, o.ts2, o.ts3, o.ts4, o.ts5, o.ts6, o.ts7}; pg8::EpiSwiglu E{WSP(bf16_t, WS_HM), DFF, 28};
                pg8::gemm_phase(stage, g, S, E);
                SEAM(pb + 9);
            }
            if (PHON(10) && IN_PH(pb + 10)) { const Frame F = reframe(F0); const int L = layer + opaque0(); LAS unsigned char* stage = F.lds + LDS_STAGE; LAS unsigned char* wscr = F.lds + LDS_STAGE + F.wave * 16384; (void)wscr; (void)stage;
                const MoeOff o = moe_offsets(F, L, nullptr);
                pg8::Gemm g{WSP(const bf16_t, WS_HM), WSP(const bf16_t, WS_WMD) + (size_t)(L >> 1) * 8 * 1024 * DFF, DFF, DFF, DFF, VAR};
                pg8::OrderMoe S{o.ts8, 4, F.G, F.bid, o.ts1, o.ts2, o.ts3, o.ts4, o.ts5, o.ts6, o.ts7}; pg8::EpiBf16 E{WSP(bf16_t, WS_YM), 1024, 4};
                pg8::gemm_phase(stage, g, S, E);
                SEAM(pb + 10);
            }
            if (PHON(11) && IN_PH(pb + 11)) { const Frame F = reframe(F0); const int L = layer + opaque0(); LAS unsigned char* stage = F.lds + LDS_STAGE; LAS unsigned char* wscr = F.lds + LDS_STAGE + F.wave * 16384; (void)wscr; (void)stage; ln2_phase<true>(F, L); SEAM(pb + 11); }
        }
    }
#undef IN_PH
#undef SEAM
}

extern "C" void kernel_launch(void* const* d_in, const int* in_sizes, int n_in, void* d_out, int out_size, void* d_ws, size_t ws_size, hipStream_t stream) {
    static int grid = 0;
    if (grid == 0) {
        if (n_in != 36 || out_size != T * D || ws_size < WS_END) { fprintf(stderr, "kernel_launch: unexpected problem (n_in %d, out %d, ws %zu < %zu)\n", n_in, out_size, ws_size, (size_t)WS_END); grid = -1; return; }
        int dev = 0, cus = 0, per_cu = 0;
        if (hipGetDevice(&dev) != hipSuccess || hipDeviceGetAttribute(&cus, hipDeviceAttributeMultiprocessorCount, dev) != hipSuccess) { grid = -1; return; }
        if (hipFuncSetAttribute((const void*)hybrid_fwd, hipFuncAttributeMaxDynamicSharedMemorySize, LDS_BYTES) != hipSuccess) { fprintf(stderr, "kernel_launch: hipFuncSetAttribute failed\n"); grid = -1; return; }
        if (hipOccupancyMaxActiveBlocksPerMultiprocessor(&per_cu, (const void*)hybrid_fwd, 512, LDS_BYTES) != hipSuccess || per_cu < 1) fprintf(stderr, "kernel_launch: occupancy query says %d\n", per_cu);
        (void)hipGetLastError();
        if (cus != 256) { fprintf(stderr, "kernel_launch: built for 256 CUs, device has %d\n", cus); }
        grid = 256;
    }
    if (grid < 0) return;
    (void)hipMemsetAsync((char*)d_ws + WS_CTL, 0, CTL_BYTES, stream);
    Args a{};
    for (int i = 0; i < 36; ++i) a.in[i] = d_in[i];
    a.out = (float*)d_out; a.ws = (unsigned char*)d_ws;
    if (DUP_PHASE >= 0) {
        a.ph_lo = 0; a.ph_hi = DUP_PHASE + 1; a.bar_region = 0; hipLaunchKernelGGL(hybrid_fwd, dim3(grid), dim3(512), LDS_BYTES, stream, a);
        for (int n = 0; n < DUP_N; ++n) { a.ph_lo = DUP_PHASE; a.ph_hi = DUP_PHASE + 1; a.bar_region = 1; a.variant = DUP_VARIANT; hipLaunchKernelGGL(hybrid_fwd, dim3(grid), dim3(512), LDS_BYTES, stream, a); }
        a.variant = 0;
        if (DUP_PHASE + 1 < N_PHASES) { a.ph_lo = DUP_PHASE + 1; a.ph_hi = N_PHASES; a.bar_region = 2; hipLaunchKernelGGL(hybrid_fwd, dim3(grid), dim3(512), LDS_BYTES, stream, a); }
    } else if (MK_N_LAUNCHES == 1) {
        a.ph_lo = 0; a.ph_hi = N_PHASES;
        hipLaunchKernelGGL(hybrid_fwd, dim3(grid), dim3(512), LDS_BYTES, stream, a);
    } else {
        for (int p = 0; p < N_PHASES; ++p) { a.ph_lo = p; a.ph_hi = p + 1; hipLaunchKernelGGL(hybrid_fwd, dim3(grid), dim3(512), LDS_BYTES, stream, a); }
    }
    const hipError_t le = hipPeekAtLastError();
    if (le != hipSuccess) fprintf(stderr, "kernel_launch: launch failed: %s\n", hipGetErrorName(le));
}
```

Baseline: 5.867 ms.

## Run FFN and MoE GEMMs in FP8 with scaled MFMA

```diff
diff --git a/kernel.hip b/kernel.hip
--- a/kernel.hip
+++ b/kernel.hip
@@ -48,6 +48,7 @@
 constexpr size_t WS_RTE = WS_STAGE + 373 * MiB, WS_RTI = WS_STAGE + 389 * MiB;
 constexpr size_t WS_HFF = WS_STAGE, WS_XG = WS_STAGE, WS_HM = WS_STAGE + 68 * MiB, WS_YM = WS_STAGE + 306 * MiB;
 constexpr size_t WS_END = WS_STAGE + 405 * MiB;
+constexpr size_t WS_X8 = 236 * MiB;
 constexpr size_t S5P_ABAR = 0, S5P_BM = 64 * 1024, S5P_CM = 384 * 1024, S5P_LB = 704 * 1024;
 constexpr size_t TOK_E = 0, TOK_POS = 128 * 1024, TOK_W = 256 * 1024, TOK_SLOT = 384 * 1024;
 constexpr int CW_BAR = 4096, CW_MOE = 32768;
@@ -60,10 +61,13 @@
 __device__ __forceinline__ float bf2f(bf16_t b) { return __uint_as_float(((unsigned)b) << 16); }
 __device__ __forceinline__ unsigned cvt_pk_bf16(float lo, float hi) { unsigned r; asm volatile("v_cvt_pk_bf16_f32 %0, %1, %2" : "=v"(r) : "v"(lo), "v"(hi)); return r; }
 __device__ __forceinline__ bf16_t f2bf(float f) { return (bf16_t)(cvt_pk_bf16(f, 0.f) & 0xffffu); }
+__device__ __forceinline__ unsigned cvt4_fp8(float a, float b, float c, float d) { int w = 0; w = __builtin_amdgcn_cvt_pk_fp8_f32(a, b, w, false); w = __builtin_amdgcn_cvt_pk_fp8_f32(c, d, w, true); return (unsigned)w; }
 __device__ __forceinline__ float sigmoidf_(float x) { return 1.0f / (1.0f + __expf(-x)); }
 __device__ __forceinline__ float siluf_(float x) { return x / (1.0f + __expf(-x)); }
 __device__ __forceinline__ float gelu_tanh(float v) { const float z = 0.7978845608028654f * (v + 0.044715f * v * v * v); const float th = 1.0f - 2.0f / (__expf(2.0f * z) + 1.0f); return 0.5f * v * (1.0f + th); }
 __device__ __forceinline__ f32x4 mfma16(bf16x8 a, bf16x8 b, f32x4 c) { return __builtin_amdgcn_mfma_f32_16x16x32_bf16(a, b, c, 0, 0, 0); }
+typedef int i32x8 __attribute__((ext_vector_type(8)));
+typedef int i32x4 __attribute__((ext_vector_type(4)));
 union Frag { bf16x8 v; unsigned u[4]; u32x2 d[2]; u32x4 q; unsigned short h[8]; };
 #define WSYNC() asm volatile("s_waitcnt lgkmcnt(0)" ::: "memory")
 #define VM_WAIT() asm volatile("s_waitcnt vmcnt(0)" ::: "memory")
@@ -80,7 +84,7 @@
 __host__ __device__ __forceinline__ int perm32(int rho) { const int n = rho >> 4, i = rho & 15; return 8 * (i >> 2) + 4 * n + (i & 3); }
 
 struct Unit { int pm, pn, ak; };
-struct Gemm { const bf16_t* A; const bf16_t* Bt; int lda, ldb, K, flags; };
+struct Gemm { const void* A; const void* Bt; int lda, ldb, K, flags; };
 
 struct OrderStd {
     int nM, nN, nwg, G, c;
@@ -119,26 +123,34 @@
 __device__ __forceinline__ void gemm_phase(LAS unsigned char* lds, const Gemm g, const Sched& S, const Epi& E) {
     int oz_; asm volatile("s_mov_b32 %0, 0" : "=s"(oz_));
     const int tid = threadIdx.x + oz_, wid = __builtin_amdgcn_readfirstlane(tid >> 6), lane = tid & 63, wr = wid >> 2, wc = wid & 3, fr = lane & 15, fq = lane >> 4;
-    const int nt = (g.K + oz_) / BK;
-    unsigned voffA[2], voffB[2];
+    constexpr int ESZ = Epi::FP8 ? 1 : 2;
+    const int nt = (g.K * ESZ + oz_) / (BK * 2);
+    unsigned voffA[2], voffB[2]; const unsigned hoffA = Epi::HALF_M ? 0u : (unsigned)(HALF * g.lda * ESZ), hoffB = (unsigned)(HALF * g.ldb * ESZ);
 #pragma unroll
     for (int i = 0; i < 2; ++i) { int R, C; stage_rc(tid * 16 + i * 8192, R, C); const int Rb = Epi::PERM ? ((R & ~31) + perm32(R & 31)) : R;
-        voffA[i] = (unsigned)(R * g.lda + C) * 2u; voffB[i] = (unsigned)(Rb * g.ldb + C) * 2u; }
+        voffA[i] = (unsigned)(R * g.lda * ESZ + C * 2); voffB[i] = (unsigned)(Rb * g.ldb * ESZ + C * 2); }
     const size_t kstep = (size_t)(BK * 2);
-    const size_t hstepA = (size_t)HALF * g.lda * 2, hstepB = (size_t)HALF * g.ldb * 2;
+    const size_t hstepA = (size_t)HALF * g.lda * ESZ, hstepB = (size_t)HALF * g.ldb * ESZ;
     static_assert(!Epi::HALF_M || SP2, "HALF_M needs the SP2 loop");
     const size_t tstepA = Epi::HALF_M ? hstepA : 2 * hstepA, tstepB = 2 * hstepB;
     const size_t hA2 = Epi::HALF_M ? 0 : hstepA;
     const unsigned ldsw = (unsigned)wid * 1024u;
-    const int aoff = lds_byte(wr * 64 + fr, fq * 8), boff = lds_byte(wc * 32 + fr, fq * 8);
+    const int aoff = lds_byte(wr * 64 + fr, Epi::FP8 ? fq * 16 : fq * 8), boff = lds_byte(wc * 32 + fr, Epi::FP8 ? fq * 16 : fq * 8);
 #define PG8_SA(b, h) (((b) * 2 + (h)) * HTB)
 #define PG8_SB(b, h) ((4 + (b) * 2 + (h)) * HTB)
-#define PG8_STAGE(bufoff, gbase, voff) do { _Pragma("unroll") for (int _i = 0; _i < 2; ++_i) \
-        __builtin_amdgcn_global_load_lds((const unsigned*)((const char*)(gbase) + (voff)[_i]), (LAS unsigned*)(lds + (bufoff) + ldsw + _i * 8192), 16, 0, 0); } while (0)
-#define PG8_LDA(dst, b, h) do { _Pragma("unroll") for (int m = 0; m < 4; ++m) _Pragma("unroll") for (int k = 0; k < 2; ++k) dst[m][k] = *(const LAS bf16x8*)(lds + PG8_SA(b, h) + aoff + m * 2048 + k * 1024); } while (0)
-#define PG8_LDB(dst, b, h) do { _Pragma("unroll") for (int n = 0; n < 2; ++n) _Pragma("unroll") for (int k = 0; k < 2; ++k) dst[n][k] = *(const LAS bf16x8*)(lds + PG8_SB(b, h) + boff + n * 2048 + k * 1024); } while (0)
-#define PG8_MMA(ai, bj, At, Bt) do { __builtin_amdgcn_s_setprio(1); _Pragma("unroll") for (int m = 0; m < 4; ++m) _Pragma("unroll") for (int n = 0; n < 2; ++n) _Pragma("unroll") for (int k = 0; k < 2; ++k) \
-        acc[ai][bj][m][n] = __builtin_amdgcn_mfma_f32_16x16x32_bf16(Bt[n][k], At[m][k], acc[ai][bj][m][n], 0, 0, 0); __builtin_amdgcn_s_setprio(0); } while (0)
+#define voffAh voffA, hoffA
+#define voffBh voffB, hoffB
+#define PG8_STAGE(...) PG8_STAGE_(__VA_ARGS__, 0u)
+#define PG8_STAGE_(bufoff, gbase, voff, hoff, ...) do { _Pragma("unroll") for (int _i = 0; _i < 2; ++_i) { unsigned vo_ = (voff)[_i] + (hoff); asm volatile("" : "+v"(vo_)); \
+        __builtin_amdgcn_global_load_lds((const unsigned*)((const char*)(gbase) + vo_), (LAS unsigned*)(lds + (bufoff) + ldsw + _i * 8192), 16, 0, 0); } } while (0)
+#define PG8_LDA(dst, b, h) do { if constexpr (Epi::FP8) { _Pragma("unroll") for (int m = 0; m < 4; ++m) { const i32x4 lo_ = *(const LAS i32x4*)(lds + PG8_SA(b, h) + aoff + m * 2048), hi_ = *(const LAS i32x4*)(lds + PG8_SA(b, h) + aoff + m * 2048 + 16); dst##8[m] = __builtin_shufflevector(lo_, hi_, 0, 1, 2, 3, 4, 5, 6, 7); } } \
+        else { _Pragma("unroll") for (int m = 0; m < 4; ++m) _Pragma("unroll") for (int k = 0; k < 2; ++k) dst[m][k] = *(const LAS bf16x8*)(lds + PG8_SA(b, h) + aoff + m * 2048 + k * 1024); } } while (0)
+#define PG8_LDB(dst, b, h) do { if constexpr (Epi::FP8) { _Pragma("unroll") for (int n = 0; n < 2; ++n) { const i32x4 lo_ = *(const LAS i32x4*)(lds + PG8_SB(b, h) + boff + n * 2048), hi_ = *(const LAS i32x4*)(lds + PG8_SB(b, h) + boff + n * 2048 + 16); dst##8[n] = __builtin_shufflevector(lo_, hi_, 0, 1, 2, 3, 4, 5, 6, 7); } } \
+        else { _Pragma("unroll") for (int n = 0; n < 2; ++n) _Pragma("unroll") for (int k = 0; k < 2; ++k) dst[n][k] = *(const LAS bf16x8*)(lds + PG8_SB(b, h) + boff + n * 2048 + k * 1024); } } while (0)
+#define PG8_MMA(ai, bj, At, Bt) do { __builtin_amdgcn_s_setprio(1); if constexpr (Epi::FP8) { _Pragma("unroll") for (int m = 0; m < 4; ++m) _Pragma("unroll") for (int n = 0; n < 2; ++n) \
+            asm volatile("v_mfma_scale_f32_16x16x128_f8f6f4 %0, %1, %2, %0, %3, %3 op_sel_hi:[0,0,0]" : "+v"(acc[ai][bj][m][n]) : "v"(Bt##8[n]), "v"(At##8[m]), "v"(scl8)); } \
+        else { _Pragma("unroll") for (int m = 0; m < 4; ++m) _Pragma("unroll") for (int n = 0; n < 2; ++n) _Pragma("unroll") for (int k = 0; k < 2; ++k) \
+            acc[ai][bj][m][n] = __builtin_amdgcn_mfma_f32_16x16x32_bf16(Bt[n][k], At[m][k], acc[ai][bj][m][n], 0, 0, 0); } __builtin_amdgcn_s_setprio(0); } while (0)
 #define PG8_WAIT_V(n) asm volatile("s_waitcnt vmcnt(" #n ")" ::: "memory")
 #define PG8_WAIT_L(n) asm volatile("s_waitcnt lgkmcnt(" #n ")" ::: "memory")
 #define PG8_BAR __builtin_amdgcn_s_barrier()
@@ -154,58 +166,59 @@
             for (int m = 0; m < 4; ++m)
 #pragma unroll
                 for (int n = 0; n < 2; ++n) acc[a][b][m][n] = (f32x4){0.f, 0.f, 0.f, 0.f};
-    bf16x8 At[4][2], B0[2][2], B1[2][2];
-    const char* cA = (const char*)g.A + (size_t)cur.pm * tstepA + (size_t)cur.ak * 2; const char* cB = (const char*)g.Bt + (size_t)cur.pn * tstepB;
+    bf16x8 At[4][2], B0[2][2], B1[2][2]; i32x8 At8[4], B08[2], B18[2]; const int scl8 = 0x7f7f7f7f;
+    const char* cA = (const char*)g.A + (size_t)cur.pm * tstepA + (size_t)cur.ak * ESZ; const char* cB = (const char*)g.Bt + (size_t)cur.pn * tstepB;
     if constexpr (SP2) {
-        PG8_STAGE(PG8_SB(0, 0), cB, voffB); PG8_STAGE(PG8_SB(0, 1), cB + hstepB, voffB); PG8_STAGE(PG8_SA(0, 0), cA, voffA); PG8_STAGE(PG8_SA(0, 1), cA + hA2, voffA);
+        PG8_STAGE(PG8_SB(0, 0), cB, voffB); PG8_STAGE(PG8_SB(0, 1), cB, voffBh); PG8_STAGE(PG8_SA(0, 0), cA, voffA); PG8_STAGE(PG8_SA(0, 1), cA, voffAh);
         if (wr == 1) PG8_BAR;
         PG8_WAIT_V(2); PG8_BAR;
-        PG8_STAGE(PG8_SB(1, 0), cB + kstep, voffB); PG8_STAGE(PG8_SA(1, 0), cA + kstep, voffA); PG8_STAGE(PG8_SB(1, 1), cB + hstepB + kstep, voffB);
+        PG8_STAGE(PG8_SB(1, 0), cB + kstep, voffB); PG8_STAGE(PG8_SA(1, 0), cA + kstep, voffA); PG8_STAGE(PG8_SB(1, 1), cB + kstep, voffBh);
         PG8_WAIT_V(6); PG8_BAR;
     } else {
-        PG8_STAGE(PG8_SB(0, 0), cB, voffB); PG8_STAGE(PG8_SA(0, 0), cA, voffA); PG8_STAGE(PG8_SB(0, 1), cB + hstepB, voffB); PG8_STAGE(PG8_SA(0, 1), cA + hstepA, voffA);
+        PG8_STAGE(PG8_SB(0, 0), cB, voffB); PG8_STAGE(PG8_SA(0, 0), cA, voffA); PG8_STAGE(PG8_SB(0, 1), cB, voffBh); PG8_STAGE(PG8_SA(0, 1), cA, voffAh);
         if (wr == 1) PG8_BAR;
         PG8_WAIT_V(4); PG8_BAR;
-        PG8_STAGE(PG8_SB(1, 0), cB + kstep, voffB); PG8_STAGE(PG8_SA(1, 0), cA + kstep, voffA); PG8_STAGE(PG8_SB(1, 1), cB + hstepB + kstep, voffB);
+        PG8_STAGE(PG8_SB(1, 0), cB + kstep, voffB); PG8_STAGE(PG8_SA(1, 0), cA + kstep, voffA); PG8_STAGE(PG8_SB(1, 1), cB + kstep, voffBh);
         PG8_WAIT_V(6); PG8_BAR;
     }
     for (;;) {
         const bool has_next = S.next(ui + 1, nxt);
-        const char* nA = has_next ? (const char*)g.A + (size_t)nxt.pm * tstepA + (size_t)nxt.ak * 2 : cA; const char* nB = has_next ? (const char*)g.Bt + (size_t)nxt.pn * tstepB : cB;
+        const char* nA = has_next ? (const char*)g.A + (size_t)nxt.pm * tstepA + (size_t)nxt.ak * ESZ : cA; const char* nB = has_next ? (const char*)g.Bt + (size_t)nxt.pn * tstepB : cB;
         for (int t = 0; t < nt; t += 2) {
             const bool last = (t == nt - 2);
             const char* a1 = cA + (size_t)(t + 1) * kstep;
             const char* a2 = last ? nA : cA + (size_t)(t + 2) * kstep; const char* b2 = last ? nB : cB + (size_t)(t + 2) * kstep;
             const char* a3 = a2 + kstep; const char* b3 = b2 + kstep;
             if constexpr (SP2) {
-            PG8_LDB(B0, 0, 0); PG8_LDB(B1, 0, 1); PG8_SCHED; PG8_LDA(At, 0, 0); PG8_STAGE(PG8_SA(1, 1), a1 + hA2, voffA);
+            PG8_LDB(B0, 0, 0); PG8_LDB(B1, 0, 1); PG8_SCHED; PG8_LDA(At, 0, 0); PG8_STAGE(PG8_SA(1, 1), a1, voffAh);
             PG8_WAIT_V(8); PG8_WAIT_L(0); PG8_BAR; PG8_MMA(0, 0, At, B0); PG8_MMA(0, 1, At, B1); PG8_BAR; PG8_SCHED;
-            if constexpr (!Epi::HALF_M) PG8_LDA(At, 0, 1); PG8_STAGE(PG8_SB(0, 0), b2, voffB); PG8_STAGE(PG8_SB(0, 1), b2 + hstepB, voffB); PG8_STAGE(PG8_SA(0, 0), a2, voffA);
+            if constexpr (!Epi::HALF_M) PG8_LDA(At, 0, 1); PG8_STAGE(PG8_SB(0, 0), b2, voffB); PG8_STAGE(PG8_SB(0, 1), b2, voffBh); PG8_STAGE(PG8_SA(0, 0), a2, voffA);
             PG8_WAIT_V(8); PG8_WAIT_L(0); PG8_BAR; if constexpr (!Epi::HALF_M) { PG8_MMA(1, 0, At, B0); PG8_MMA(1, 1, At, B1); } PG8_BAR; PG8_SCHED;
-            PG8_LDB(B0, 1, 0); PG8_LDB(B1, 1, 1); PG8_SCHED; PG8_LDA(At, 1, 0); PG8_STAGE(PG8_SA(0, 1), a2 + hA2, voffA);
+            PG8_LDB(B0, 1, 0); PG8_LDB(B1, 1, 1); PG8_SCHED; PG8_LDA(At, 1, 0); PG8_STAGE(PG8_SA(0, 1), a2, voffAh);
             PG8_WAIT_V(8); PG8_WAIT_L(0); PG8_BAR; PG8_MMA(0, 0, At, B0); PG8_MMA(0, 1, At, B1); PG8_BAR; PG8_SCHED;
-            if constexpr (!Epi::HALF_M) PG8_LDA(At, 1, 1); PG8_STAGE(PG8_SB(1, 0), b3, voffB); PG8_STAGE(PG8_SB(1, 1), b3 + hstepB, voffB); PG8_STAGE(PG8_SA(1, 0), a3, voffA);
+            if constexpr (!Epi::HALF_M) PG8_LDA(At, 1, 1); PG8_STAGE(PG8_SB(1, 0), b3, voffB); PG8_STAGE(PG8_SB(1, 1), b3, voffBh); PG8_STAGE(PG8_SA(1, 0), a3, voffA);
             PG8_WAIT_V(8); PG8_WAIT_L(0); PG8_BAR; if constexpr (!Epi::HALF_M) { PG8_MMA(1, 0, At, B0); PG8_MMA(1, 1, At, B1); } PG8_BAR; PG8_SCHED;
             } else {
-            PG8_LDB(B0, 0, 0); PG8_SCHED; PG8_LDA(At, 0, 0); PG8_STAGE(PG8_SA(1, 1), a1 + hstepA, voffA);
+            PG8_LDB(B0, 0, 0); PG8_SCHED; PG8_LDA(At, 0, 0); PG8_STAGE(PG8_SA(1, 1), a1, voffAh);
             PG8_WAIT_L(8); PG8_BAR; PG8_WAIT_L(0); PG8_MMA(0, 0, At, B0); PG8_BAR; PG8_SCHED;
             PG8_LDB(B1, 0, 1); PG8_STAGE(PG8_SB(0, 0), b2, voffB);
             PG8_BAR; PG8_WAIT_L(0); PG8_MMA(0, 1, At, B1); PG8_BAR;
             PG8_LDA(At, 0, 1); PG8_STAGE(PG8_SA(0, 0), a2, voffA);
             PG8_BAR; PG8_WAIT_L(0); PG8_MMA(1, 0, At, B0); PG8_BAR; PG8_SCHED;
-            PG8_STAGE(PG8_SB(0, 1), b2 + hstepB, voffB);
+            PG8_STAGE(PG8_SB(0, 1), b2, voffBh);
             PG8_WAIT_V(6); PG8_BAR; PG8_MMA(1, 1, At, B1); PG8_BAR;
-            PG8_LDB(B0, 1, 0); PG8_SCHED; PG8_LDA(At, 1, 0); PG8_STAGE(PG8_SA(0, 1), a2 + hstepA, voffA);
+            PG8_LDB(B0, 1, 0); PG8_SCHED; PG8_LDA(At, 1, 0); PG8_STAGE(PG8_SA(0, 1), a2, voffAh);
             PG8_WAIT_L(8); PG8_BAR; PG8_WAIT_L(0); PG8_MMA(0, 0, At, B0); PG8_BAR; PG8_SCHED;
             PG8_LDB(B1, 1, 1); PG8_STAGE(PG8_SB(1, 0), b3, voffB);
             PG8_BAR; PG8_WAIT_L(0); PG8_MMA(0, 1, At, B1); PG8_BAR;
             PG8_LDA(At, 1, 1); PG8_STAGE(PG8_SA(1, 0), a3, voffA);
             PG8_BAR; PG8_WAIT_L(0); PG8_MMA(1, 0, At, B0); PG8_BAR; PG8_SCHED;
-            PG8_STAGE(PG8_SB(1, 1), b3 + hstepB, voffB);
+            PG8_STAGE(PG8_SB(1, 1), b3, voffBh);
             PG8_WAIT_V(6); PG8_BAR; PG8_MMA(1, 1, At, B1); PG8_BAR;
             }
         }
         if constexpr (ALIGN_EPI) { if (wr == 0) PG8_BAR; }
+        if constexpr (Epi::FP8) { asm volatile("s_nop 15\n\ts_nop 15\n\ts_nop 15" ::: "memory"); }
         { int vz_; asm volatile("v_mov_b32 %0, 0" : "=v"(vz_)); if (!(g.flags & 1)) E(acc, cur, wr, wc, fr + vz_, fq); }
         if (!has_next) break;
 #pragma unroll
@@ -225,6 +238,9 @@
 #undef PG8_SA
 #undef PG8_SB
 #undef PG8_STAGE
+#undef PG8_STAGE_
+#undef voffAh
+#undef voffBh
 #undef PG8_LDA
 #undef PG8_LDB
 #undef PG8_MMA
@@ -235,9 +251,10 @@
 }
 
 typedef f32x4 Acc[2][2][4][2];
-struct EpiBf16 {
-    static constexpr bool PERM = true, HALF_M = false;
-    bf16_t* O; int ldc; int ncol;
+template <bool F8>
+struct EpiBf16T {
+    static constexpr bool PERM = true, HALF_M = false, FP8 = F8;
+    bf16_t* O; int ldc; int ncol; float sc;
     __device__ __forceinline__ void operator()(const Acc& acc, const Unit& u, int wr, int wc, int fr, int fq) const {
         const int row0 = u.pm * BM + wr * 64 + fr, col0 = (u.pn % ncol) * BM + wc * 32 + 8 * fq;
 #pragma unroll
@@ -245,31 +262,32 @@
 #pragma unroll
             for (int m = 0; m < 4; ++m) { bf16_t* rowp = O + (size_t)(row0 + ai * HALF + m * 16) * ldc + col0;
 #pragma unroll
-                for (int bj = 0; bj < 2; ++bj) { const f32x4 v0 = acc[ai][bj][m][0], v1 = acc[ai][bj][m][1];
+                for (int bj = 0; bj < 2; ++bj) { const f32x4 v0 = acc[ai][bj][m][0] * sc, v1 = acc[ai][bj][m][1] * sc;
                     u32x4 w; w.x = cvt_pk_bf16(v0[0], v0[1]); w.y = cvt_pk_bf16(v0[2], v0[3]); w.z = cvt_pk_bf16(v1[0], v1[1]); w.w = cvt_pk_bf16(v1[2], v1[3]);
                     *(u32x4*)(rowp + bj * HALF) = w; } }
     }
 };
-struct EpiSwiglu {
-    static constexpr bool PERM = true, HALF_M = false;
-    bf16_t* O; int ldc; int ncol;
+typedef EpiBf16T<false> EpiBf16;
+struct EpiSwiglu8 {
+    static constexpr bool PERM = true, HALF_M = false, FP8 = true;
+    unsigned char* O; int ldc; int ncol;
     __device__ __forceinline__ void operator()(const Acc& acc, const Unit& u, int wr, int wc, int fr, int fq) const {
         const int row0 = u.pm * BM + wr * 64 + fr, col0 = (u.pn % ncol) * HALF + wc * 32 + 8 * fq;
 #pragma unroll
         for (int ai = 0; ai < 2; ++ai)
 #pragma unroll
-            for (int m = 0; m < 4; ++m) { bf16_t* rowp = O + (size_t)(row0 + ai * HALF + m * 16) * ldc + col0;
+            for (int m = 0; m < 4; ++m) { unsigned char* rowp = O + (size_t)(row0 + ai * HALF + m * 16) * ldc + col0;
                 float o[8];
 #pragma unroll
                 for (int n = 0; n < 2; ++n)
 #pragma unroll
-                    for (int j = 0; j < 4; ++j) o[n * 4 + j] = siluf_(acc[ai][0][m][n][j]) * acc[ai][1][m][n][j];
-                u32x4 w; w.x = cvt_pk_bf16(o[0], o[1]); w.y = cvt_pk_bf16(o[2], o[3]); w.z = cvt_pk_bf16(o[4], o[5]); w.w = cvt_pk_bf16(o[6], o[7]);
-                *(u32x4*)rowp = w; }
+                    for (int j = 0; j < 4; ++j) o[n * 4 + j] = siluf_(acc[ai][0][m][n][j] * 0.015625f) * (acc[ai][1][m][n][j] * 0.25f);
+                u32x2 w; w.x = cvt4_fp8(o[0], o[1], o[2], o[3]); w.y = cvt4_fp8(o[4], o[5], o[6], o[7]);
+                *(u32x2*)rowp = w; }
     }
 };
 struct EpiSigMul {
-    static constexpr bool PERM = true, HALF_M = false;
+    static constexpr bool PERM = true, HALF_M = false, FP8 = false;
     bf16_t* O; int ldc; const bf16_t* P; int ldp;
     __device__ __forceinline__ void operator()(const Acc& acc, const Unit& u, int wr, int wc, int fr, int fq) const {
         const int row0 = u.pm * BM + wr * 64 + fr, col0 = u.pn * BM + wc * 32 + 8 * fq;
@@ -290,7 +308,7 @@
     }
 };
 struct EpiBranch {
-    static constexpr bool PERM = true, HALF_M = false;
+    static constexpr bool PERM = true, HALF_M = false, FP8 = false;
     const bf16_t* Hg; float* tmp; bf16_t* mixb;
     __device__ __forceinline__ void operator()(const Acc& acc, const Unit& u, int wr, int wc, int fr, int fq) const {
         const int n4 = u.pn >> 2, ct = u.pn & 3;
@@ -317,7 +335,7 @@
     }
 };
 struct EpiBranchH {
-    static constexpr bool PERM = true, HALF_M = true;
+    static constexpr bool PERM = true, HALF_M = true, FP8 = false;
     const bf16_t* Hg; bf16_t* mixb;
     __device__ __forceinline__ void operator()(Acc& acc, const Unit& u, int wr, int wc, int fr, int fq) const {
         const int n4 = u.pn >> 2, ct = u.pn & 3;
@@ -336,9 +354,10 @@
                     *(u32x4*)(mixb + r * 1024 + c) = w; } } }
     }
 };
-struct EpiResid {
-    static constexpr bool PERM = false, HALF_M = false;
-    const float* base; float* out; const bf16_t* add;
+template <bool F8>
+struct EpiResidT {
+    static constexpr bool PERM = false, HALF_M = false, FP8 = F8;
+    const float* base; float* out; const bf16_t* add; float sc;
     __device__ __forceinline__ void operator()(const Acc& acc, const Unit& u, int wr, int wc, int fr, int fq) const {
         const int row0 = u.pm * BM + wr * 64 + fr, col0 = u.pn * BM + wc * 32 + 4 * fq;
 #pragma unroll
@@ -348,14 +367,15 @@
 #pragma unroll
                 for (int bj = 0; bj < 2; ++bj)
 #pragma unroll
-                    for (int n = 0; n < 2; ++n) { const size_t o = off + bj * HALF + n * 16; const f32x4 bs = *(const f32x4*)(base + o); f32x4 v = bs * ALPHA + acc[ai][bj][m][n];
+                    for (int n = 0; n < 2; ++n) { const size_t o = off + bj * HALF + n * 16; const f32x4 bs = *(const f32x4*)(base + o); f32x4 v = bs * ALPHA + acc[ai][bj][m][n] * sc;
                         if (add) { const u32x2 av = *(const u32x2*)(add + o); v[0] += __uint_as_float(av.x << 16); v[1] += __uint_as_float(av.x & 0xffff0000u); v[2] += __uint_as_float(av.y << 16); v[3] += __uint_as_float(av.y & 0xffff0000u); }
                         *(f32x4*)(out + o) = v; }
                 if (m & 1) asm volatile("" ::: "memory"); }
     }
 };
+typedef EpiResidT<false> EpiResid;
 struct EpiQ {
-    static constexpr bool PERM = false, HALF_M = false;
+    static constexpr bool PERM = false, HALF_M = false, FP8 = false;
     bf16_t* Qb; const float* ropeM; const LAS float* rs;
     __device__ __forceinline__ void operator()(const Acc& acc, const Unit& u, int wr, int wc, int fr, int fq) const {
 #pragma unroll
@@ -374,7 +394,7 @@
     }
 };
 struct EpiKV {
-    static constexpr bool PERM = false, HALF_M = false;
+    static constexpr bool PERM = false, HALF_M = false, FP8 = false;
     bf16_t* Kb; bf16_t* Vt; const LAS float* rs;
     __device__ __forceinline__ void operator()(const Acc& acc, const Unit& u, int wr, int wc, int fr, int fq) const {
 #pragma unroll
@@ -488,6 +508,29 @@
         *(u32x4*)(WT + (size_t)(drow0 + n) * ldd + k0 + 8 * c) = o; }
     WSYNC();
 }
+__device__ __forceinline__ void tr_item8(const float* W, int N, unsigned char* WT, int ldd, int drow0, int k0, int n0, float scale, LAS float* scr, int lane) {
+#pragma unroll 8
+    for (int i = 0; i < 32; ++i) { const int kk = 2 * i + (lane >> 5); scr[kk * 33 + (lane & 31)] = W[(size_t)(k0 + kk) * N + n0 + (lane & 31)]; }
+    WSYNC();
+    const int c = lane & 3;
+#pragma unroll
+    for (int j = 0; j < 2; ++j) { const int n = (lane >> 2) + 16 * j; const LAS float* s = scr + (16 * c) * 33 + n;
+        u32x4 o;
+        o.x = cvt4_fp8(s[0 * 33] * scale, s[1 * 33] * scale, s[2 * 33] * scale, s[3 * 33] * scale); o.y = cvt4_fp8(s[4 * 33] * scale, s[5 * 33] * scale, s[6 * 33] * scale, s[7 * 33] * scale);
+        o.z = cvt4_fp8(s[8 * 33] * scale, s[9 * 33] * scale, s[10 * 33] * scale, s[11 * 33] * scale); o.w = cvt4_fp8(s[12 * 33] * scale, s[13 * 33] * scale, s[14 * 33] * scale, s[15 * 33] * scale);
+        *(u32x4*)(WT + (size_t)(drow0 + n) * ldd + k0 + 16 * c) = o; }
+    WSYNC();
+}
+template <int MAP>
+__device__ __forceinline__ bool tr_job8(int& r, const float* W, int batch, int K, int N, unsigned char* dst, size_t dstride, int ldd, float scale, LAS float* scr, int lane) {
+    const int nkb = K / 64, nnb = N / 32, per = nkb * nnb, total = per * batch;
+    if (r >= total) { r -= total; return false; }
+    const int bi = r / per, q = r % per, kb = q / nnb, nb = q % nnb, n0 = nb * 32;
+    int drow0;
+    if (MAP == 0) drow0 = n0; else drow0 = (n0 >> 7) * 256 + (n0 & 127) + (MAP == 3 ? 128 : 0);
+    tr_item8(W + (size_t)bi * K * N, N, dst + (size_t)bi * dstride, ldd, drow0, kb * 64, n0, scale, scr, lane);
+    return true;
+}
 __device__ __forceinline__ int win_map(int n) {
     if (n < 448) return n;
     if (n < 576) return C_CKV + (n - 448);
@@ -510,13 +553,13 @@
     constexpr int NITEMS = 4 * 16 * 211 + 4 * 4 * 8 + 4 * 3 * 12 + 4 * 2 * 16 + 16 * 4 * 32 + 4 * 16 * 32 + 2 * 2 * 16 * 112 + 2 * 56 * 32 + 2 * 16 * 16 * 112 + 16 * 56 * 32 + 4 * 16 * 32 + 4 * 4 * 32;
     for (int it = F.gw; it < NITEMS; it += F.NGW) {
         int r = it;
-        if (tr_job<2>(r, IN_F(29), 16, 1024, DFF, WSP(bf16_t, WS_WMU), (size_t)7168 * 1024, 1024, nullptr, 0, scr, lane)) continue;
-        if (tr_job<3>(r, IN_F(30), 16, 1024, DFF, WSP(bf16_t, WS_WMU), (size_t)7168 * 1024, 1024, nullptr, 0, scr, lane)) continue;
-        if (tr_job<0>(r, IN_F(31), 16, DFF, 1024, WSP(bf16_t, WS_WMD), (size_t)1024 * DFF, DFF, nullptr, 0, scr, lane)) continue;
+        if (tr_job8<2>(r, IN_F(29), 16, 1024, DFF, WSP(unsigned char, WS_WMU), (size_t)7168 * 1024, 1024, 64.0f, scr, lane)) continue;
+        if (tr_job8<3>(r, IN_F(30), 16, 1024, DFF, WSP(unsigned char, WS_WMU), (size_t)7168 * 1024, 1024, 64.0f, scr, lane)) continue;
+        if (tr_job8<0>(r, IN_F(31), 16, DFF, 1024, WSP(unsigned char, WS_WMD), (size_t)1024 * DFF, DFF, 128.0f, scr, lane)) continue;
         if (tr_job<1>(r, IN_F(3), 4, 1024, 6752, WSP(bf16_t, WS_WIN), (size_t)HP * 1024, 1024, nullptr, 0, scr, lane)) continue;
-        if (tr_job<2>(r, IN_F(25), 2, 1024, DFF, WSP(bf16_t, WS_WFFU), (size_t)7168 * 1024, 1024, nullptr, 0, scr, lane)) continue;
-        if (tr_job<3>(r, IN_F(26), 2, 1024, DFF, WSP(bf16_t, WS_WFFU), (size_t)7168 * 1024, 1024, nullptr, 0, scr, lane)) continue;
-        if (tr_job<0>(r, IN_F(27), 2, DFF, 1024, WSP(bf16_t, WS_WFFD), (size_t)1024 * DFF, DFF, nullptr, 0, scr, lane)) continue;
+        if (tr_job8<2>(r, IN_F(25), 2, 1024, DFF, WSP(unsigned char, WS_WFFU), (size_t)7168 * 1024, 1024, 64.0f, scr, lane)) continue;
+        if (tr_job8<3>(r, IN_F(26), 2, 1024, DFF, WSP(unsigned char, WS_WFFU), (size_t)7168 * 1024, 1024, 64.0f, scr, lane)) continue;
+        if (tr_job8<0>(r, IN_F(27), 2, DFF, 1024, WSP(unsigned char, WS_WFFD), (size_t)1024 * DFF, DFF, 128.0f, scr, lane)) continue;
         if (tr_job<0>(r, IN_F(21), 16, 256, 1024, WSP(bf16_t, WS_WB), (size_t)1024 * 256, 256, nullptr, 0, scr, lane)) continue;
         if (tr_job<0>(r, IN_F(22), 4, 1024, 1024, WSP(bf16_t, WS_WO), (size_t)1024 * 1024, 1024, nullptr, 0, scr, lane)) continue;
         if (tr_job<0>(r, IN_F(32), 4, 1024, 1024, WSP(bf16_t, WS_WPG), (size_t)1024 * 1024, 1024, nullptr, 0, scr, lane)) continue;
@@ -947,7 +990,7 @@
     for (int db = 0; db < 4; ++db) { u32x2 wv; wv.x = cvt_pk_bf16(O[db][0] * inv, O[db][1] * inv); wv.y = cvt_pk_bf16(O[db][2] * inv, O[db][3] * inv); *(u32x2*)(Y + 16 * db + 4 * g4) = wv; }
 }
 
-__device__ __forceinline__ void ln_row_write(f32x4 (&v)[4], const float* g, const float* bta, float* of, bf16_t* ob, int lane) {
+__device__ __forceinline__ void ln_row_write(f32x4 (&v)[4], const float* g, const float* bta, float* of, bf16_t* ob, int lane, unsigned char* o8 = nullptr) {
     float s = 0.f;
 #pragma unroll
     for (int j = 0; j < 4; ++j) s += (v[j][0] + v[j][1]) + (v[j][2] + v[j][3]);
@@ -957,7 +1000,8 @@
     const float rstd = rsqrtf(wave_sum(s2) * (1.0f / 1024.0f) + EPS);
 #pragma unroll
     for (int j = 0; j < 4; ++j) { const f32x4 gg = *(const f32x4*)(g + 4 * lane + 256 * j), bb = *(const f32x4*)(bta + 4 * lane + 256 * j); v[j] = v[j] * rstd * gg + bb;
-        *(f32x4*)(of + 4 * lane + 256 * j) = v[j]; u32x2 w; w.x = cvt_pk_bf16(v[j][0], v[j][1]); w.y = cvt_pk_bf16(v[j][2], v[j][3]); *(u32x2*)(ob + 4 * lane + 256 * j) = w; }
+        *(f32x4*)(of + 4 * lane + 256 * j) = v[j]; u32x2 w; w.x = cvt_pk_bf16(v[j][0], v[j][1]); w.y = cvt_pk_bf16(v[j][2], v[j][3]); *(u32x2*)(ob + 4 * lane + 256 * j) = w;
+        if (o8) *(unsigned*)(o8 + 4 * lane + 256 * j) = cvt4_fp8(v[j][0], v[j][1], v[j][2], v[j][3]); }
 }
 template <bool MOE>
 __device__ __forceinline__ void ln1_phase(const Frame& F, int layer) {
@@ -979,7 +1023,7 @@
         if (lr + 8 < rows_per_blk) {
 #pragma unroll
             for (int j = 0; j < 4; ++j) nv[j] = *(const f32x4*)(xr + 8 * 1024 + 4 * lane + 256 * j); }
-        ln_row_write(v, IN_F(23) + layer * 1024, IN_F(24) + layer * 1024, xr, XB + (size_t)t * 1024, lane);
+        ln_row_write(v, IN_F(23) + layer * 1024, IN_F(24) + layer * 1024, xr, XB + (size_t)t * 1024, lane, WSP(unsigned char, WS_X8) + (size_t)t * 1024);
         if (MOE) {
             float lg[8];
 #pragma unroll
@@ -1027,19 +1071,19 @@
 __device__ __forceinline__ int moe_ts(const MoeOff& o, int e) { return e == 0 ? o.ts0 : e == 1 ? o.ts1 : e == 2 ? o.ts2 : e == 3 ? o.ts3 : e == 4 ? o.ts4 : e == 5 ? o.ts5 : e == 6 ? o.ts6 : o.ts7; }
 __device__ __forceinline__ void moe_gather(const Frame& F, int layer) {
     int cnt[8]; const MoeOff o = moe_offsets(F, layer, cnt);
-    const int lane = F.lane; const bf16_t* XB = WSP(const bf16_t, WS_XB); bf16_t* XG = WSP(bf16_t, WS_XG);
+    const int lane = F.lane; const unsigned char* X8 = WSP(const unsigned char, WS_X8); unsigned char* XG = WSP(unsigned char, WS_XG);
     const int* te = (const int*)(F.ws + WS_TOK + TOK_E); const int* tp = (const int*)(F.ws + WS_TOK + TOK_POS); int* tsl = (int*)(F.ws + WS_TOK + TOK_SLOT);
     for (int i0 = F.gw * 4; i0 < T * 2; i0 += F.NGW * 4) {
-        int ee[4], pp[4]; u32x4 a[4], c[4];
-#pragma unroll
-        for (int q = 0; q < 4; ++q) { ee[q] = te[i0 + q]; pp[q] = tp[i0 + q]; const u32x4* src = (const u32x4*)(XB + (size_t)((i0 + q) >> 1) * 1024); a[q] = src[lane]; c[q] = src[64 + lane]; }
-#pragma unroll
-        for (int q = 0; q < 4; ++q) { const int slot = moe_ts(o, ee[q]) * 256 + pp[q]; u32x4* dst = (u32x4*)(XG + (size_t)slot * 1024); dst[lane] = a[q]; dst[64 + lane] = c[q]; if (lane == 0) tsl[i0 + q] = slot; }
+        int ee[4], pp[4]; u32x4 a[4];
+#pragma unroll
+        for (int q = 0; q < 4; ++q) { ee[q] = te[i0 + q]; pp[q] = tp[i0 + q]; a[q] = ((const u32x4*)(X8 + (size_t)((i0 + q) >> 1) * 1024))[lane]; }
+#pragma unroll
+        for (int q = 0; q < 4; ++q) { const int slot = moe_ts(o, ee[q]) * 256 + pp[q]; ((u32x4*)(XG + (size_t)slot * 1024))[lane] = a[q]; if (lane == 0) tsl[i0 + q] = slot; }
     }
     int npad_pre = 0;
 #pragma unroll
     for (int e = 0; e < 8; ++e) { const int start = moe_ts(o, e) * 256 + cnt[e], end = (e == 7 ? o.ts8 : moe_ts(o, e + 1)) * 256, np = end - start;
-        for (int i = F.gw; i < np; i += F.NGW) { u32x4* dst = (u32x4*)(XG + (size_t)(start + i) * 1024); dst[lane] = (u32x4){0u, 0u, 0u, 0u}; dst[64 + lane] = (u32x4){0u, 0u, 0u, 0u}; }
+        for (int i = F.gw; i < np; i += F.NGW) ((u32x4*)(XG + (size_t)(start + i) * 1024))[lane] = (u32x4){0u, 0u, 0u, 0u};
         npad_pre += np; }
     (void)npad_pre;
 }
@@ -1094,11 +1138,11 @@
         const bool moe = (layer & 1) != 0;
         if (PHON(0) && IN_PH(pb + 0)) { const Frame F = reframe(F0); const int L = layer + opaque0(); LAS unsigned char* stage = F.lds + LDS_STAGE; LAS unsigned char* wscr = F.lds + LDS_STAGE + F.wave * 16384; (void)wscr; (void)stage;
             { pg8::Gemm g{WSP(const bf16_t, WS_XB), WSP(const bf16_t, WS_WIN) + (size_t)L * HP * 1024, 1024, 1024, 1024, VAR};
-              pg8::OrderStd S; S.init(T / 256, HP / 256, F.G, F.bid); pg8::EpiBf16 E{WSP(bf16_t, WS_H), HP, HP / 256};
+              pg8::OrderStd S; S.init(T / 256, HP / 256, F.G, F.bid); pg8::EpiBf16 E{WSP(bf16_t, WS_H), HP, HP / 256, 1.0f};
               pg8::gemm_phase(stage, g, S, E); }
             { const int L2 = L + opaque0(); pg8::Gemm g{WSP(const bf16_t, WS_PB) + (size_t)L2 * T * 256, WSP(const bf16_t, WS_WPP) + (size_t)L2 * 1024 * 256, 256, 256, 256, VAR};
               const int nshort = F.G - (1728 % F.G); pg8::OrderLin S{(F.G == 256) ? F.bid - 192 : F.bid, (F.G == 256) ? 64 : F.G, 256, 4}; (void)nshort;
-              pg8::EpiBf16 E{WSP(bf16_t, WS_PP), 1024, 4};
+              pg8::EpiBf16 E{WSP(bf16_t, WS_PP), 1024, 4, 1.0f};
               pg8::gemm_phase(stage, g, S, E); }
             SEAM(pb + 0);
         }
@@ -1166,15 +1210,15 @@
         }
         if (PHON(6) && IN_PH(pb + 6)) { const Frame F = reframe(F0); const int L = layer + opaque0(); LAS unsigned char* stage = F.lds + LDS_STAGE; LAS unsigned char* wscr = F.lds + LDS_STAGE + F.wave * 16384; (void)wscr; (void)stage;
             pg8::Gemm g{WSP(const bf16_t, WS_MIXB), WSP(const bf16_t, WS_WO) + (size_t)L * 1024 * 1024, 1024, 1024, 1024, VAR};
-            pg8::OrderStd S; S.init(T / 256, 4, F.G, F.bid); pg8::EpiResid E{L == 0 ? IN_F(0) : (const float*)F.out, F.out, nullptr};
+            pg8::OrderStd S; S.init(T / 256, 4, F.G, F.bid); pg8::EpiResid E{L == 0 ? IN_F(0) : (const float*)F.out, F.out, nullptr, 1.0f};
             pg8::gemm_phase(stage, g, S, E);
             SEAM(pb + 6);
         }
         if (PHON(7) && IN_PH(pb + 7)) { const Frame F = reframe(F0); const int L = layer + opaque0(); LAS unsigned char* stage = F.lds + LDS_STAGE; LAS unsigned char* wscr = F.lds + LDS_STAGE + F.wave * 16384; (void)wscr; (void)stage; if (moe) ln1_phase<true>(F, L); else ln1_phase<false>(F, L); SEAM(pb + 7); }
         if (!moe) {
             if (PHON(8) && IN_PH(pb + 8)) { const Frame F = reframe(F0); const int L = layer + opaque0(); LAS unsigned char* stage = F.lds + LDS_STAGE; LAS unsigned char* wscr = F.lds + LDS_STAGE + F.wave * 16384; (void)wscr; (void)stage;
-                { pg8::Gemm g{WSP(const bf16_t, WS_XB), WSP(const bf16_t, WS_WFFU) + (size_t)(L >> 1) * 7168 * 1024, 1024, 1024, 1024, VAR};
-                  pg8::OrderStd S; S.init(T / 256, 28, F.G, F.bid); pg8::EpiSwiglu E{WSP(bf16_t, WS_HFF), DFF, 28};
+                { pg8::Gemm g{WSP(const unsigned char, WS_X8), WSP(const unsigned char, WS_WFFU) + (size_t)(L >> 1) * 7168 * 1024, 1024, 1024, 1024, VAR};
+                  pg8::OrderStd S; S.init(T / 256, 28, F.G, F.bid); pg8::EpiSwiglu8 E{WSP(unsigned char, WS_HFF), DFF, 28};
                   pg8::gemm_phase(stage, g, S, E); }
                 { const int L2 = L + opaque0(); pg8::Gemm g{WSP(const bf16_t, WS_XB), WSP(const bf16_t, WS_WPG) + (size_t)L2 * 1024 * 1024, 1024, 1024, 1024, VAR};
                   pg8::OrderStd S; S.init(T / 256, 4, F.G, F.bid); pg8::EpiSigMul E{WSP(bf16_t, WS_PLE), 1024, WSP(const bf16_t, WS_PP), 1024};
@@ -1182,8 +1226,8 @@
                 SEAM(pb + 8);
             }
             if (PHON(9) && IN_PH(pb + 9)) { const Frame F = reframe(F0); const int L = layer + opaque0(); LAS unsigned char* stage = F.lds + LDS_STAGE; LAS unsigned char* wscr = F.lds + LDS_STAGE + F.wave * 16384; (void)wscr; (void)stage;
-                pg8::Gemm g{WSP(const bf16_t, WS_HFF), WSP(const bf16_t, WS_WFFD) + (size_t)(L >> 1) * 1024 * DFF, DFF, DFF, DFF, VAR};
-                pg8::OrderStd S; S.init(T / 256, 4, F.G, F.bid); pg8::EpiResid E{(const float*)F.out, F.out, WSP(const bf16_t, WS_PLE)};
+                pg8::Gemm g{WSP(const unsigned char, WS_HFF), WSP(const unsigned char, WS_WFFD) + (size_t)(L >> 1) * 1024 * DFF, DFF, DFF, DFF, VAR};
+                pg8::OrderStd S; S.init(T / 256, 4, F.G, F.bid); pg8::EpiResidT<true> E{(const float*)F.out, F.out, WSP(const bf16_t, WS_PLE), 0.00048828125f};
                 pg8::gemm_phase(stage, g, S, E);
                 SEAM(pb + 9);
             }
@@ -1198,15 +1242,15 @@
             }
             if (PHON(9) && IN_PH(pb + 9)) { const Frame F = reframe(F0); const int L = layer + opaque0(); LAS unsigned char* stage = F.lds + LDS_STAGE; LAS unsigned char* wscr = F.lds + LDS_STAGE + F.wave * 16384; (void)wscr; (void)stage;
                 const MoeOff o = moe_offsets(F, L, nullptr);
-                pg8::Gemm g{WSP(const bf16_t, WS_XG), WSP(const bf16_t, WS_WMU) + (size_t)(L >> 1) * 8 * 7168 * 1024, 1024, 1024, 1024, VAR};
-                pg8::OrderMoe S{o.ts8, 28, F.G, F.bid, o.ts1, o.ts2, o.ts3, o.ts4, o.ts5, o.ts6, o.ts7}; pg8::EpiSwiglu E{WSP(bf16_t, WS_HM), DFF, 28};
+                pg8::Gemm g{WSP(const unsigned char, WS_XG), WSP(const unsigned char, WS_WMU) + (size_t)(L >> 1) * 8 * 7168 * 1024, 1024, 1024, 1024, VAR};
+                pg8::OrderMoe S{o.ts8, 28, F.G, F.bid, o.ts1, o.ts2, o.ts3, o.ts4, o.ts5, o.ts6, o.ts7}; pg8::EpiSwiglu8 E{WSP(unsigned char, WS_HM), DFF, 28};
                 pg8::gemm_phase(stage, g, S, E);
                 SEAM(pb + 9);
             }
             if (PHON(10) && IN_PH(pb + 10)) { const Frame F = reframe(F0); const int L = layer + opaque0(); LAS unsigned char* stage = F.lds + LDS_STAGE; LAS unsigned char* wscr = F.lds + LDS_STAGE + F.wave * 16384; (void)wscr; (void)stage;
                 const MoeOff o = moe_offsets(F, L, nullptr);
-                pg8::Gemm g{WSP(const bf16_t, WS_HM), WSP(const bf16_t, WS_WMD) + (size_t)(L >> 1) * 8 * 1024 * DFF, DFF, DFF, DFF, VAR};
-                pg8::OrderMoe S{o.ts8, 4, F.G, F.bid, o.ts1, o.ts2, o.ts3, o.ts4, o.ts5, o.ts6, o.ts7}; pg8::EpiBf16 E{WSP(bf16_t, WS_YM), 1024, 4};
+                pg8::Gemm g{WSP(const unsigned char, WS_HM), WSP(const unsigned char, WS_WMD) + (size_t)(L >> 1) * 8 * 1024 * DFF, DFF, DFF, DFF, VAR};
+                pg8::OrderMoe S{o.ts8, 4, F.G, F.bid, o.ts1, o.ts2, o.ts3, o.ts4, o.ts5, o.ts6, o.ts7}; pg8::EpiBf16T<true> E{WSP(bf16_t, WS_YM), 1024, 4, 0.00048828125f};
                 pg8::gemm_phase(stage, g, S, E);
                 SEAM(pb + 10);
             }
```

Measured after the change: 4.997 ms. -14.8%, faster.
